# Performance work log

Measured on AMD Instinct MI355X. Metric: run time of the kernel, lower is better.

## Reference

```python
"""One inference step of a hybrid decoder trunk (DEPTH layers) for two request groups sharing one set of weights.

Each layer: RMSNorm -> ONE combined input projection whose columns are partitioned into
  GLA branch   (q, k, v, SiLU gate path, rank-16 forget-gate code)
  RetNet branch (q, k, v, SiLU gate path)
  two per-channel merge-gate logits (one per branch).
GLA: gated linear attention with data-dependent per-key-channel decay alpha = sigmoid(.)^(1/16).
RetNet: retention with per-head fixed decay gamma_h = 1 - 2^(-5-h) and rotary phase on q/k.
Both run in chunkwise-recurrent form (per-token causal recurrence S_t = diag(a_t) S_{t-1} + k_t v_t^T, o_t = q_t S_t).
Branch outputs: per-head RMSNorm, times SiLU gate, merged by sigmoid gates, ONE output projection, residual add.
Then a per-layer input embedding: h += sigmoid(RMSNorm(h) W_pg) * (p[i] W_pp). Final RMSNorm.

Inputs:
  x_prompt (BATCH, SEQ, D_MODEL), x_sample (DEC_BATCH, DEC_SEQ, D_MODEL)
  state_gla (DEPTH, DEC_BATCH, GLA_HEADS, GLA_DK, GLA_DV)  recurrent GLA state after PAST_LEN tokens
  state_ret (DEPTH, DEC_BATCH, RET_HEADS, RET_DK, RET_DV)  recurrent retention state after PAST_LEN tokens
  p_prompt (DEPTH, BATCH, SEQ, PLE_DIM), p_sample (DEPTH, DEC_BATCH, DEC_SEQ, PLE_DIM)
  weights (stacked over DEPTH) and final norm gain.
Outputs tuple:
  (y_prompt (BATCH, SEQ, D_MODEL),
   y_sample (DEC_BATCH, DEC_SEQ, D_MODEL),
   new_state_gla_prompt (DEPTH, BATCH, GLA_HEADS, GLA_DK, GLA_DV),
   new_state_ret_prompt (DEPTH, BATCH, RET_HEADS, RET_DK, RET_DV),
   new_state_gla_sample (DEPTH, DEC_BATCH, GLA_HEADS, GLA_DK, GLA_DV),
   new_state_ret_sample (DEPTH, DEC_BATCH, RET_HEADS, RET_DK, RET_DV))
"""
import jax, jax.numpy as jnp
from jax import lax
import numpy as np

D_MODEL = 2048
BATCH = 4
SEQ = 2048
DEPTH = 1
DEC_BATCH = 128
DEC_SEQ = 1
PAST_LEN = 16384

PLE_DIM = 256
GLA_HEADS = 4
GLA_DK = D_MODEL // 2 // GLA_HEADS
GLA_DV = D_MODEL // GLA_HEADS
GLA_RANK = 16
GLA_TAU = 16.0
RET_HEADS = 8
RET_DK = D_MODEL // RET_HEADS
RET_DV = D_MODEL // RET_HEADS
ROPE_BASE = 10000.0
CHUNK = 64
EPS = 1e-6

GLA_QK = GLA_HEADS * GLA_DK
GLA_V = GLA_HEADS * GLA_DV
RET_QK = RET_HEADS * RET_DK
RET_V = RET_HEADS * RET_DV
IN_SPLITS = (GLA_QK, GLA_QK, GLA_V, GLA_V, GLA_RANK, RET_QK, RET_QK, RET_V, RET_V, D_MODEL, D_MODEL)
N_IN = GLA_QK * 2 + GLA_V * 2 + GLA_RANK + RET_QK * 2 + RET_V * 2 + D_MODEL * 2


def rmsnorm(x, g=None):
    xf = x.astype(jnp.float32)
    y = xf * lax.rsqrt(jnp.mean(xf * xf, axis=-1, keepdims=True) + EPS)
    if g is not None:
        y = y * g.astype(jnp.float32)
    return y.astype(x.dtype)


def rotary(x, pos):
    half = x.shape[-1] // 2
    inv = 1.0 / (ROPE_BASE ** jnp.linspace(0.0, 1.0, half, dtype=jnp.float32))
    ang = pos[:, None] * inv[None, :]
    cos = jnp.cos(ang)[None, :, None, :]
    sin = jnp.sin(ang)[None, :, None, :]
    xf = x.astype(jnp.float32)
    x1, x2 = xf[..., :half], xf[..., half:]
    return jnp.concatenate([x1 * cos - x2 * sin, x1 * sin + x2 * cos], axis=-1).astype(x.dtype)


def chunked_linear_recurrence(q, k, v, log_a, state):
    """Per-token recurrence S_t = diag(exp(log_a_t)) S_{t-1} + k_t v_t^T, o_t = q_t^T S_t,
    evaluated block-wise (blocks of CHUNK positions) with a scan over blocks.
    q, k: (B, L, H, dk); v: (B, L, H, dv); log_a: (B, L, H, dk) or (B, L, H, 1) (scalar per head);
    state: (B, H, dk, dv). Returns o (B, L, H, dv) and the final state."""
    B, L, H, dk = q.shape
    dv = v.shape[-1]
    da = log_a.shape[-1]
    c = min(CHUNK, L)
    n = -(-L // c)
    pad = n * c - L

    def blocks(t):
        t = jnp.pad(t.astype(jnp.float32), ((0, 0), (0, pad), (0, 0), (0, 0)))
        return t.reshape(B, n, c, H, t.shape[-1]).transpose(1, 0, 3, 2, 4)

    qs, ks, vs, als = blocks(q), blocks(k), blocks(v), blocks(log_a)
    causal = jnp.tril(jnp.ones((c, c), dtype=bool))

    def step(S, blk):
        qc, kc, vc, ac = blk
        b = jnp.cumsum(ac, axis=2)
        diff = jnp.where(causal[:, :, None], b[:, :, :, None, :] - b[:, :, None, :, :], -jnp.inf)
        decay = jnp.exp(diff)
        if da == 1:
            A = jnp.einsum('bhtk,bhsk->bhts', qc, kc) * decay[..., 0]
        else:
            A = jnp.einsum('bhtk,bhsk,bhtsk->bhts', qc, kc, decay)
        o = (jnp.einsum('bhtk,bhkv->bhtv', qc * jnp.exp(b), S)
             + jnp.einsum('bhts,bhsv->bhtv', A, vc))
        b_last = b[:, :, -1:, :]
        S = (jnp.exp(b_last[:, :, 0, :, None]) * S
             + jnp.einsum('bhsk,bhsv->bhkv', kc * jnp.exp(b_last - b), vc))
        return S, o

    S, o = lax.scan(step, state.astype(jnp.float32), (qs, ks, vs, als))
    o = o.transpose(1, 0, 3, 2, 4).reshape(B, n * c, H, dv)[:, :L]
    return o.astype(v.dtype), S.astype(state.dtype)


def hybrid_layer(x, p, pos, st_gla, st_ret, norm_mix, w_in, w_gla_up, b_gla, gla_norm,
                 w_out, norm_ple, w_ple_gate, w_ple_proj):
    B, L, _ = x.shape
    u = rmsnorm(x, norm_mix)
    z = u @ w_in
    offs = np.cumsum(IN_SPLITS)[:-1].tolist()
    q_a, k_a, v_a, g_a, r_a, q_b, k_b, v_b, g_b, m_a, m_b = jnp.split(z, offs, axis=-1)

    q_a = q_a.reshape(B, L, GLA_HEADS, GLA_DK) * (GLA_DK ** -0.5)
    k_a = k_a.reshape(B, L, GLA_HEADS, GLA_DK)
    v_a = v_a.reshape(B, L, GLA_HEADS, GLA_DV)
    log_alpha = jax.nn.log_sigmoid((r_a @ w_gla_up + b_gla).astype(jnp.float32)) / GLA_TAU
    log_alpha = log_alpha.reshape(B, L, GLA_HEADS, GLA_DK)
    o_a, new_gla = chunked_linear_recurrence(q_a, k_a, v_a, log_alpha, st_gla)
    o_a = rmsnorm(o_a, gla_norm).reshape(B, L, GLA_V) * jax.nn.silu(g_a)

    q_b = rotary(q_b.reshape(B, L, RET_HEADS, RET_DK), pos)
    k_b = rotary(k_b.reshape(B, L, RET_HEADS, RET_DK), pos) * (RET_DK ** -0.5)
    v_b = v_b.reshape(B, L, RET_HEADS, RET_DV)
    log_gamma = jnp.log(1.0 - jnp.exp2(-5.0 - jnp.arange(RET_HEADS, dtype=jnp.float32)))
    log_g = jnp.broadcast_to(log_gamma[None, None, :, None], (B, L, RET_HEADS, 1))
    o_b, new_ret = chunked_linear_recurrence(q_b, k_b, v_b, log_g, st_ret)
    o_b = rmsnorm(o_b).reshape(B, L, RET_V) * jax.nn.silu(g_b)

    merged = jax.nn.sigmoid(m_a) * o_a + jax.nn.sigmoid(m_b) * o_b
    h = x + merged @ w_out

    gate = jax.nn.sigmoid(rmsnorm(h, norm_ple) @ w_ple_gate)
    h = h + gate * (p @ w_ple_proj)
    return h, new_gla, new_ret


def setup_inputs(seed: int = 0) -> dict:
    key = jax.random.key(seed)
    ks = jax.random.split(key, 16)

    def nrm(k, shape, s):
        return jax.random.normal(k, shape, jnp.float32) * s

    return {
        'x_prompt': nrm(ks[0], (BATCH, SEQ, D_MODEL), 1.0),
        'x_sample': nrm(ks[1], (DEC_BATCH, DEC_SEQ, D_MODEL), 1.0),
        'state_gla': nrm(ks[2], (DEPTH, DEC_BATCH, GLA_HEADS, GLA_DK, GLA_DV), 0.5),
        'state_ret': nrm(ks[3], (DEPTH, DEC_BATCH, RET_HEADS, RET_DK, RET_DV), 0.5),
        'p_prompt': nrm(ks[4], (DEPTH, BATCH, SEQ, PLE_DIM), 1.0),
        'p_sample': nrm(ks[5], (DEPTH, DEC_BATCH, DEC_SEQ, PLE_DIM), 1.0),
        'norm_mix': 1.0 + nrm(ks[6], (DEPTH, D_MODEL), 0.02),
        'w_in': nrm(ks[7], (DEPTH, D_MODEL, N_IN), D_MODEL ** -0.5),
        'w_gla_up': nrm(ks[8], (DEPTH, GLA_RANK, GLA_QK), GLA_RANK ** -0.5),
        'b_gla': nrm(ks[9], (DEPTH, GLA_QK), 0.1),
        'gla_norm': 1.0 + nrm(ks[10], (DEPTH, GLA_DV), 0.02),
        'w_out': nrm(ks[11], (DEPTH, D_MODEL, D_MODEL), D_MODEL ** -0.5),
        'norm_ple': 1.0 + nrm(ks[12], (DEPTH, D_MODEL), 0.02),
        'w_ple_gate': nrm(ks[13], (DEPTH, D_MODEL, D_MODEL), D_MODEL ** -0.5),
        'w_ple_proj': nrm(ks[14], (DEPTH, PLE_DIM, D_MODEL), PLE_DIM ** -0.5),
        'norm_final': 1.0 + nrm(ks[15], (D_MODEL,), 0.02),
    }


def reference(x_prompt, x_sample, state_gla, state_ret, p_prompt, p_sample, norm_mix, w_in,
              w_gla_up, b_gla, gla_norm, w_out, norm_ple, w_ple_gate, w_ple_proj, norm_final):
    Bp, Lp, _ = x_prompt.shape
    Bs, Ls, _ = x_sample.shape
    pos_prompt = jnp.arange(Lp, dtype=jnp.float32)
    pos_sample = PAST_LEN + jnp.arange(Ls, dtype=jnp.float32)
    hp, hs = x_prompt, x_sample
    gla_p, ret_p, gla_s, ret_s = [], [], [], []
    for i in range(DEPTH):
        lw = (norm_mix[i], w_in[i], w_gla_up[i], b_gla[i], gla_norm[i], w_out[i],
              norm_ple[i], w_ple_gate[i], w_ple_proj[i])
        z_gla = jnp.zeros((Bp, GLA_HEADS, GLA_DK, GLA_DV), x_prompt.dtype)
        z_ret = jnp.zeros((Bp, RET_HEADS, RET_DK, RET_DV), x_prompt.dtype)
        hp, sg, sr = hybrid_layer(hp, p_prompt[i], pos_prompt, z_gla, z_ret, *lw)
        gla_p.append(sg)
        ret_p.append(sr)
        hs, sg, sr = hybrid_layer(hs, p_sample[i], pos_sample, state_gla[i], state_ret[i], *lw)
        gla_s.append(sg)
        ret_s.append(sr)
    y_prompt = rmsnorm(hp, norm_final)
    y_sample = rmsnorm(hs, norm_final)
    return (y_prompt, y_sample, jnp.stack(gla_p), jnp.stack(ret_p), jnp.stack(gla_s), jnp.stack(ret_s))
```

## Files before the change

### kernel.hip

```cpp
#include <hip/hip_runtime.h>
#include <cstdio>
#include <cstdint>
namespace pg8 {
#define PG8_LAS __attribute__((address_space(3)))
typedef unsigned short bf16_t;
typedef short bf16x8 __attribute__((ext_vector_type(8)));
typedef float f32x4 __attribute__((ext_vector_type(4)));
typedef unsigned u32x4 __attribute__((ext_vector_type(4)));
constexpr int BM = 256, BK = 64, HALF = 128, HTB = HALF * BK * 2  , STAGE_BYTES = 8 * HTB, NXCD = 8, WGM = 8;

__host__ __device__ __forceinline__ int lds_byte(int r, int c) { const int st = (r >> 4) * 2 + (c >> 5), rr = r & 15, cc = c & 31, ob = rr * 64 + cc * 2; return st * 1024 + (ob ^ (((ob >> 9) & 1) << 5)); }
__host__ __device__ __forceinline__ void stage_rc(int b, int& R, int& C) { const int st = b / 1024, sb = b % 1024, swz = sb ^ (((sb >> 9) & 1) << 5); R = (st >> 1) * 16 + swz / 64; C = (st & 1) * 32 + (swz % 64) / 2; }
__host__ __device__ __forceinline__ int perm32(int rho) { const int n = rho >> 4, i = rho & 15; return 8 * (i >> 2) + 4 * n + (i & 3); }

struct Unit { int pm, pn, k0, nt, kind; };
struct Gemm { const bf16_t* A; const bf16_t* Bt; int M, N, K; };

struct StaticOrder {
    int nM, nN, nwg, G, c;
    __host__ __device__ void init(int M, int N, int G_, int c_) { nM = M / BM; nN = N / BM; nwg = nM * nN; G = G_; c = c_; }
    __host__ __device__ bool next(int i, Unit& u) const {
        const long L = (long)i * G + c; if (L >= nwg) return false;
        int wgid = (int)L; { const int q = nwg / NXCD, r = nwg % NXCD, xcd = wgid % NXCD, off = wgid / NXCD; wgid = (xcd < r ? xcd * (q + 1) : r * (q + 1) + (xcd - r) * q) + off; }
        const int nig = WGM * nN, gid = wgid / nig, fm = gid * WGM, gsz = (nM - fm) < WGM ? (nM - fm) : WGM;
        u.pm = fm + ((wgid % nig) % gsz); u.pn = (wgid % nig) / gsz; u.k0 = 0; u.nt = 0; u.kind = 0; return true;
    }
    __device__ __forceinline__ void a_ready(const Unit&) const {}
    __device__ __forceinline__ void done(const Unit&) const {}
};
struct SplitOrder {
    int nM, nN, nwg, G, c, npre, nsplit, ntk, prekind;
    __host__ __device__ void init(int nM_, int nN_, int ntk_, int nsplit_, int prekind_, int G_, int c_) { nM = nM_; nN = nN_; nwg = nM * nN; G = G_; c = c_; nsplit = nsplit_; npre = nN_ * nsplit_; ntk = ntk_; prekind = prekind_; }
    __host__ __device__ bool next(int i, Unit& u) const {
        const long L = (long)i * G + c; if (L >= npre + nwg) return false;
        if (L < npre) { const int s = (int)L; u.pm = nM; u.pn = s % nN; const int ks = s / nN; u.nt = ntk / nsplit; u.k0 = ks * u.nt; u.kind = prekind; return true; }
        int wgid = (int)(L - npre); { const int q = nwg / NXCD, r = nwg % NXCD, xcd = wgid % NXCD, off = wgid / NXCD; wgid = (xcd < r ? xcd * (q + 1) : r * (q + 1) + (xcd - r) * q) + off; }
        const int nig = WGM * nN, gid = wgid / nig, fm = gid * WGM, gsz = (nM - fm) < WGM ? (nM - fm) : WGM;
        u.pm = fm + ((wgid % nig) % gsz); u.pn = (wgid % nig) / gsz; u.k0 = 0; u.nt = ntk; u.kind = 0; return true;
    }
    __device__ __forceinline__ void a_ready(const Unit&) const {}
    __device__ __forceinline__ void done(const Unit&) const {}
};

__device__ __forceinline__ unsigned cvt_pk_bf16(float lo, float hi) { unsigned r; asm volatile("v_cvt_pk_bf16_f32 %0, %1, %2" : "=v"(r) : "v"(lo), "v"(hi)); return r; }
template <class Epi, class Sched, bool ALIGN_EPI = false, bool SP2 = false>
__device__ __forceinline__ void gemm_phase(PG8_LAS unsigned char* lds, const Gemm g, const Sched& S, const Epi& E) {
    const int tid = threadIdx.x, wid = __builtin_amdgcn_readfirstlane(tid >> 6), lane = tid & 63, wr = wid >> 2, wc = wid & 3, fr = lane & 15, fq = lane >> 4;
    const int K = g.K;
    unsigned voffA[2], voffB[2];
#pragma unroll
    for (int i = 0; i < 2; ++i) { int R, C; stage_rc(tid * 16 + i * 8192, R, C); const int Rb = Epi::PERM ? ((R & ~31) + perm32(R & 31)) : R;
        voffA[i] = (unsigned)(R * K + C) * 2u; voffB[i] = (unsigned)(Rb * K + C) * 2u; }
    const size_t kstep = (size_t)(BK * 2);
    const size_t hstep = (size_t)HALF * K * 2;
    const size_t tstep = 2 * hstep;
    const unsigned ldsw = (unsigned)wid * 1024u;
    const int aoff = lds_byte(wr * 64 + fr, fq * 8), boff = lds_byte(wc * 32 + fr, fq * 8);
#define PG8_SA(b, h) (((b) * 2 + (h)) * HTB)
#define PG8_SB(b, h) ((4 + (b) * 2 + (h)) * HTB)
#define PG8_STAGE(bufoff, gbase, voff) do { _Pragma("unroll") for (int _i = 0; _i < 2; ++_i) \
        __builtin_amdgcn_global_load_lds((const unsigned*)((const char*)(gbase) + (voff)[_i]), (PG8_LAS unsigned*)(lds + (bufoff) + ldsw + _i * 8192), 16, 0, 0); } while (0)
#define PG8_LDA(dst, b, h) do { _Pragma("unroll") for (int m = 0; m < 4; ++m) _Pragma("unroll") for (int k = 0; k < 2; ++k) dst[m][k] = *(const PG8_LAS bf16x8*)(lds + PG8_SA(b, h) + aoff + m * 2048 + k * 1024); } while (0)
#define PG8_LDB(dst, b, h) do { _Pragma("unroll") for (int n = 0; n < 2; ++n) _Pragma("unroll") for (int k = 0; k < 2; ++k) dst[n][k] = *(const PG8_LAS bf16x8*)(lds + PG8_SB(b, h) + boff + n * 2048 + k * 1024); } while (0)
#define PG8_MMA(ai, bj, At, Bt) do { __builtin_amdgcn_s_setprio(1); _Pragma("unroll") for (int m = 0; m < 4; ++m) _Pragma("unroll") for (int n = 0; n < 2; ++n) _Pragma("unroll") for (int k = 0; k < 2; ++k) \
        acc[ai][bj][m][n] = __builtin_amdgcn_mfma_f32_16x16x32_bf16(Bt[n][k], At[m][k], acc[ai][bj][m][n], 0, 0, 0); __builtin_amdgcn_s_setprio(0); } while (0)
#define PG8_WAIT_V(n) asm volatile("s_waitcnt vmcnt(" #n ")" ::: "memory")
#define PG8_WAIT_L(n) asm volatile("s_waitcnt lgkmcnt(" #n ")" ::: "memory")
#define PG8_BAR __builtin_amdgcn_s_barrier()
#define PG8_SCHED __builtin_amdgcn_sched_barrier(0)
    Unit cur, nxt; int ui = 0;
    if (!S.next(0, cur)) return;
    f32x4 acc[2][2][4][2];
#pragma unroll
    for (int a = 0; a < 2; ++a)
#pragma unroll
        for (int b = 0; b < 2; ++b)
#pragma unroll
            for (int m = 0; m < 4; ++m)
#pragma unroll
                for (int n = 0; n < 2; ++n) acc[a][b][m][n] = (f32x4){0.f, 0.f, 0.f, 0.f};
    bf16x8 At[4][2], B0[2][2], B1[2][2];
    const char* cA = (const char*)g.A + (size_t)cur.pm * tstep + (size_t)cur.k0 * kstep; const char* cB = (const char*)g.Bt + (size_t)cur.pn * tstep + (size_t)cur.k0 * kstep;
    S.a_ready(cur);
    if constexpr (SP2) {
        PG8_STAGE(PG8_SB(0, 0), cB, voffB); PG8_STAGE(PG8_SB(0, 1), cB + hstep, voffB); PG8_STAGE(PG8_SA(0, 0), cA, voffA); PG8_STAGE(PG8_SA(0, 1), cA + hstep, voffA);
        if (wr == 1) PG8_BAR;
        PG8_WAIT_V(2); PG8_BAR;
        PG8_STAGE(PG8_SB(1, 0), cB + kstep, voffB); PG8_STAGE(PG8_SA(1, 0), cA + kstep, voffA); PG8_STAGE(PG8_SB(1, 1), cB + hstep + kstep, voffB);
        PG8_WAIT_V(6); PG8_BAR;
    } else {
        PG8_STAGE(PG8_SB(0, 0), cB, voffB); PG8_STAGE(PG8_SA(0, 0), cA, voffA); PG8_STAGE(PG8_SB(0, 1), cB + hstep, voffB); PG8_STAGE(PG8_SA(0, 1), cA + hstep, voffA);
        if (wr == 1) PG8_BAR;
        PG8_WAIT_V(4); PG8_BAR;
        PG8_STAGE(PG8_SB(1, 0), cB + kstep, voffB); PG8_STAGE(PG8_SA(1, 0), cA + kstep, voffA); PG8_STAGE(PG8_SB(1, 1), cB + hstep + kstep, voffB);
        PG8_WAIT_V(6); PG8_BAR;
    }
    for (;;) {
        const bool has_next = S.next(ui + 1, nxt);
        const char* nA = has_next ? (const char*)g.A + (size_t)nxt.pm * tstep + (size_t)nxt.k0 * kstep : cA; const char* nB = has_next ? (const char*)g.Bt + (size_t)nxt.pn * tstep + (size_t)nxt.k0 * kstep : cB;
        const int nt = cur.nt;
        for (int t = 0; t < nt; t += 2) {
            const bool last = (t == nt - 2);
            const char* a1 = cA + (size_t)(t + 1) * kstep;
            const char* a2 = last ? nA : cA + (size_t)(t + 2) * kstep; const char* b2 = last ? nB : cB + (size_t)(t + 2) * kstep;
            const char* a3 = a2 + kstep; const char* b3 = b2 + kstep;
            if (last && has_next) S.a_ready(nxt);
            if constexpr (SP2) {
            PG8_LDB(B0, 0, 0); PG8_LDB(B1, 0, 1); PG8_SCHED; PG8_LDA(At, 0, 0); PG8_STAGE(PG8_SA(1, 1), a1 + hstep, voffA);
            PG8_WAIT_V(8); PG8_WAIT_L(0); PG8_BAR; PG8_MMA(0, 0, At, B0); PG8_MMA(0, 1, At, B1); PG8_BAR; PG8_SCHED;
            PG8_LDA(At, 0, 1); PG8_STAGE(PG8_SB(0, 0), b2, voffB); PG8_STAGE(PG8_SB(0, 1), b2 + hstep, voffB); PG8_STAGE(PG8_SA(0, 0), a2, voffA);
            PG8_WAIT_V(8); PG8_WAIT_L(0); PG8_BAR; PG8_MMA(1, 0, At, B0); PG8_MMA(1, 1, At, B1); PG8_BAR; PG8_SCHED;
            PG8_LDB(B0, 1, 0); PG8_LDB(B1, 1, 1); PG8_SCHED; PG8_LDA(At, 1, 0); PG8_STAGE(PG8_SA(0, 1), a2 + hstep, voffA);
            PG8_WAIT_V(8); PG8_WAIT_L(0); PG8_BAR; PG8_MMA(0, 0, At, B0); PG8_MMA(0, 1, At, B1); PG8_BAR; PG8_SCHED;
            PG8_LDA(At, 1, 1); PG8_STAGE(PG8_SB(1, 0), b3, voffB); PG8_STAGE(PG8_SB(1, 1), b3 + hstep, voffB); PG8_STAGE(PG8_SA(1, 0), a3, voffA);
            PG8_WAIT_V(8); PG8_WAIT_L(0); PG8_BAR; PG8_MMA(1, 0, At, B0); PG8_MMA(1, 1, At, B1); PG8_BAR; PG8_SCHED;
            } else {
            PG8_LDB(B0, 0, 0); PG8_SCHED; PG8_LDA(At, 0, 0); PG8_STAGE(PG8_SA(1, 1), a1 + hstep, voffA);
            PG8_WAIT_L(8); PG8_BAR; PG8_WAIT_L(0); PG8_MMA(0, 0, At, B0); PG8_BAR; PG8_SCHED;
            PG8_LDB(B1, 0, 1); PG8_STAGE(PG8_SB(0, 0), b2, voffB);
            PG8_BAR; PG8_WAIT_L(0); PG8_MMA(0, 1, At, B1); PG8_BAR;
            PG8_LDA(At, 0, 1); PG8_STAGE(PG8_SA(0, 0), a2, voffA);
            PG8_BAR; PG8_WAIT_L(0); PG8_MMA(1, 0, At, B0); PG8_BAR; PG8_SCHED;
            PG8_STAGE(PG8_SB(0, 1), b2 + hstep, voffB);
            PG8_WAIT_V(6); PG8_BAR; PG8_MMA(1, 1, At, B1); PG8_BAR;
            PG8_LDB(B0, 1, 0); PG8_SCHED; PG8_LDA(At, 1, 0); PG8_STAGE(PG8_SA(0, 1), a2 + hstep, voffA);
            PG8_WAIT_L(8); PG8_BAR; PG8_WAIT_L(0); PG8_MMA(0, 0, At, B0); PG8_BAR; PG8_SCHED;
            PG8_LDB(B1, 1, 1); PG8_STAGE(PG8_SB(1, 0), b3, voffB);
            PG8_BAR; PG8_WAIT_L(0); PG8_MMA(0, 1, At, B1); PG8_BAR;
            PG8_LDA(At, 1, 1); PG8_STAGE(PG8_SA(1, 0), a3, voffA);
            PG8_BAR; PG8_WAIT_L(0); PG8_MMA(1, 0, At, B0); PG8_BAR; PG8_SCHED;
            PG8_STAGE(PG8_SB(1, 1), b3 + hstep, voffB);
            PG8_WAIT_V(6); PG8_BAR; PG8_MMA(1, 1, At, B1); PG8_BAR;
            }
        }
        if constexpr (ALIGN_EPI) { if (wr == 0) PG8_BAR; }
        if constexpr (!Epi::AFTER_DRAIN) { E(acc, cur, wr, wc, fr, fq); S.done(cur); }
        if (!has_next) break;
#pragma unroll
        for (int a = 0; a < 2; ++a)
#pragma unroll
            for (int b = 0; b < 2; ++b)
#pragma unroll
                for (int m = 0; m < 4; ++m)
#pragma unroll
                    for (int n = 0; n < 2; ++n) acc[a][b][m][n] = (f32x4){0.f, 0.f, 0.f, 0.f};
        cur = nxt; cA = nA; cB = nB; ++ui;
        if constexpr (ALIGN_EPI) { if (wr == 1) PG8_BAR; }
    }
    PG8_WAIT_V(0);
    if constexpr (!ALIGN_EPI) { if (wr == 0) PG8_BAR; }
    PG8_BAR;
    if constexpr (Epi::AFTER_DRAIN) { E.fused(acc, cur, wr, wc, fr, fq, lds, wid, lane); S.done(cur); }
#undef PG8_SA
#undef PG8_SB
#undef PG8_STAGE
#undef PG8_LDA
#undef PG8_LDB
#undef PG8_MMA
#undef PG8_WAIT_V
#undef PG8_WAIT_L
#undef PG8_BAR
#undef PG8_SCHED
}
}
namespace pg8 {
struct EpiZ {
    static constexpr bool PERM = true, AFTER_DRAIN = false;
    bf16_t* O; int ldc; float* slab; const float* EB; const float* COS; const float* SIN;
    __device__ __forceinline__ void operator()(const f32x4 (&acc)[2][2][4][2], const Unit& u, int wr, int wc, int fr, int fq) const {
        const int row0 = u.pm * BM + wr * 64 + fr, col0 = u.pn * BM + wc * 32 + 8 * fq;
        if (u.kind == 1) { const int ks = u.k0 / u.nt;
#pragma unroll
            for (int m = 0; m < 4; ++m) { float* sp = slab + (size_t)(ks * 128 + wr * 64 + m * 16 + fr) * ldc + col0;
#pragma unroll
                for (int bj = 0; bj < 2; ++bj) { *(f32x4*)(sp + bj * HALF) = acc[0][bj][m][0]; *(f32x4*)(sp + bj * HALF + 4) = acc[0][bj][m][1]; } }
            return; }
        const int pn = u.pn;
        if (pn < 8) {
            const bool isq = pn < 4; const int ch0 = col0 - (isq ? 0 : 1024);
#pragma unroll
            for (int ai = 0; ai < 2; ++ai)
#pragma unroll
                for (int m = 0; m < 4; ++m) { const int r = row0 + ai * HALF + m * 16; bf16_t* rowp = O + (size_t)r * ldc + col0; const float* ebp = EB + (size_t)r * 1024 + ch0;
#pragma unroll
                    for (int bj = 0; bj < 2; ++bj) { const f32x4 b0 = *(const f32x4*)(ebp + bj * HALF), b1 = *(const f32x4*)(ebp + bj * HALF + 4); f32x4 v0 = acc[ai][bj][m][0], v1 = acc[ai][bj][m][1];
#pragma unroll
                        for (int e = 0; e < 4; ++e) { v0[e] *= isq ? 0.0625f * __expf(b0[e]) : __expf(-b0[e]); v1[e] *= isq ? 0.0625f * __expf(b1[e]) : __expf(-b1[e]); }
                        u32x4 w; w.x = cvt_pk_bf16(v0[0], v0[1]); w.y = cvt_pk_bf16(v0[2], v0[3]); w.z = cvt_pk_bf16(v1[0], v1[1]); w.w = cvt_pk_bf16(v1[2], v1[3]);
                        *(u32x4*)(rowp + bj * HALF) = w; } }
            return; }
        if (pn >= 24 && pn < 40) {
            const bool isq = pn < 32; const int h = isq ? pn - 24 : pn - 32; const int i0 = wc * 32 + 8 * fq;
            const float lg = __logf(1.0f - exp2f(-5.0f - (float)h));
#pragma unroll
            for (int ai = 0; ai < 2; ++ai)
#pragma unroll
                for (int m = 0; m < 4; ++m) { const int r = row0 + ai * HALF + m * 16; bf16_t* rowp = O + (size_t)r * ldc + col0; const int pos = r & 2047; const float t1 = (float)((r & 63) + 1);
                    const float sc = isq ? __expf(lg * t1) : 0.0625f * __expf(-lg * t1);
                    const float* cp = COS + pos * 128 + i0; const float* sp = SIN + pos * 128 + i0;
                    const f32x4 c0 = *(const f32x4*)cp, c1 = *(const f32x4*)(cp + 4), s0 = *(const f32x4*)sp, s1 = *(const f32x4*)(sp + 4);
                    const f32x4 a0 = acc[ai][0][m][0], a1 = acc[ai][0][m][1], b0 = acc[ai][1][m][0], b1 = acc[ai][1][m][1];
                    const f32x4 y00 = (a0 * c0 - b0 * s0) * sc, y01 = (a1 * c1 - b1 * s1) * sc, y10 = (a0 * s0 + b0 * c0) * sc, y11 = (a1 * s1 + b1 * c1) * sc;
                    u32x4 w; w.x = cvt_pk_bf16(y00[0], y00[1]); w.y = cvt_pk_bf16(y00[2], y00[3]); w.z = cvt_pk_bf16(y01[0], y01[1]); w.w = cvt_pk_bf16(y01[2], y01[3]);
                    *(u32x4*)rowp = w;
                    w.x = cvt_pk_bf16(y10[0], y10[1]); w.y = cvt_pk_bf16(y10[2], y10[3]); w.z = cvt_pk_bf16(y11[0], y11[1]); w.w = cvt_pk_bf16(y11[2], y11[3]);
                    *(u32x4*)(rowp + HALF) = w; }
            return; }
#pragma unroll
        for (int ai = 0; ai < 2; ++ai)
#pragma unroll
            for (int m = 0; m < 4; ++m) { bf16_t* rowp = O + (size_t)(row0 + ai * HALF + m * 16) * ldc + col0;
#pragma unroll
                for (int bj = 0; bj < 2; ++bj) { const f32x4 v0 = acc[ai][bj][m][0], v1 = acc[ai][bj][m][1];
                    u32x4 w; w.x = cvt_pk_bf16(v0[0], v0[1]); w.y = cvt_pk_bf16(v0[2], v0[3]); w.z = cvt_pk_bf16(v1[0], v1[1]); w.w = cvt_pk_bf16(v1[2], v1[3]);
                    *(u32x4*)(rowp + bj * HALF) = w; } }
    }
};
struct EpiResid {
    static constexpr bool PERM = false, AFTER_DRAIN = false;
    const float* xp; const float* xs; float* H; float* slab;
    __device__ __forceinline__ void operator()(const f32x4 (&acc)[2][2][4][2], const Unit& u, int wr, int wc, int fr, int fq) const {
        const int row0 = u.pm * BM + wr * 64 + fr, col0 = u.pn * BM + wc * 32 + 4 * fq;
        if (u.kind == 1) { const int ks = u.k0 / u.nt;
#pragma unroll
            for (int m = 0; m < 4; ++m) { float* sp = slab + (size_t)(ks * 128 + wr * 64 + m * 16 + fr) * 2048 + col0;
#pragma unroll
                for (int bj = 0; bj < 2; ++bj)
#pragma unroll
                    for (int n = 0; n < 2; ++n) *(f32x4*)(sp + bj * HALF + n * 16) = acc[0][bj][m][n]; }
            return; }
#pragma unroll
        for (int ai = 0; ai < 2; ++ai)
#pragma unroll
            for (int m = 0; m < 4; ++m) { const int r = row0 + ai * HALF + m * 16;
                const float* xr = r < 8192 ? xp + (size_t)r * 2048 : xs + (size_t)(r - 8192) * 2048; const bool real = r < 8320;
                float* hp = H + (size_t)r * 2048 + col0;
#pragma unroll
                for (int bj = 0; bj < 2; ++bj)
#pragma unroll
                    for (int n = 0; n < 2; ++n) { f32x4 xv = (f32x4){0.f, 0.f, 0.f, 0.f}; if (real) xv = *(const f32x4*)(xr + col0 + bj * HALF + n * 16);
                        *(f32x4*)(hp + bj * HALF + n * 16) = acc[ai][bj][m][n] + xv; } }
    }
};
struct EpiF32 {
    static constexpr bool PERM = false, AFTER_DRAIN = false;
    float* C;
    __device__ __forceinline__ void operator()(const f32x4 (&acc)[2][2][4][2], const Unit& u, int wr, int wc, int fr, int fq) const {
        const int row0 = u.pm * BM + wr * 64 + fr, col0 = u.pn * BM + wc * 32 + 4 * fq;
#pragma unroll
        for (int ai = 0; ai < 2; ++ai)
#pragma unroll
            for (int m = 0; m < 4; ++m) { float* cp = C + (size_t)(row0 + ai * HALF + m * 16) * 2048 + col0;
#pragma unroll
                for (int bj = 0; bj < 2; ++bj)
#pragma unroll
                    for (int n = 0; n < 2; ++n) *(f32x4*)(cp + bj * HALF + n * 16) = acc[ai][bj][m][n]; }
    }
};
struct EpiGate {
    static constexpr bool PERM = false, AFTER_DRAIN = false;
    const float* H; const float* PP; float* out; float* slab;
    __device__ __forceinline__ void operator()(const f32x4 (&acc)[2][2][4][2], const Unit& u, int wr, int wc, int fr, int fq) const {
        const int row0 = u.pm * BM + wr * 64 + fr, col0 = u.pn * BM + wc * 32 + 4 * fq;
        if (u.kind == 1) { const int ks = u.k0 / u.nt;
#pragma unroll
            for (int m = 0; m < 4; ++m) { float* sp = slab + (size_t)(ks * 128 + wr * 64 + m * 16 + fr) * 2048 + col0;
#pragma unroll
                for (int bj = 0; bj < 2; ++bj)
#pragma unroll
                    for (int n = 0; n < 2; ++n) *(f32x4*)(sp + bj * HALF + n * 16) = acc[0][bj][m][n]; }
            return; }
#pragma unroll
        for (int ai = 0; ai < 2; ++ai)
#pragma unroll
            for (int m = 0; m < 4; ++m) { const int r = row0 + ai * HALF + m * 16; if (r < 8320) { const size_t off = (size_t)r * 2048 + col0;
#pragma unroll
                for (int bj = 0; bj < 2; ++bj)
#pragma unroll
                    for (int n = 0; n < 2; ++n) { const f32x4 hv = *(const f32x4*)(H + off + bj * HALF + n * 16), pv = *(const f32x4*)(PP + off + bj * HALF + n * 16), a = acc[ai][bj][m][n]; f32x4 o;
#pragma unroll
                        for (int e = 0; e < 4; ++e) o[e] = hv[e] + pv[e] / (1.f + __expf(-a[e]));
                        *(f32x4*)(out + off + bj * HALF + n * 16) = o; } } }
    }
};
}
constexpr int NWAVES = 8;
#ifndef MK_N_LAUNCHES
#define MK_N_LAUNCHES 1
#endif
constexpr int N_LAUNCHES = MK_N_LAUNCHES;
constexpr int PER_PHASE = 9;
constexpr int PROBE_PHASE = -1;
constexpr int REP0 = 1, REP1 = 1, REP3A = 1, REP3B = 1, REP4 = 1, REP5 = 1, REP6 = 1, REP7 = 1;
constexpr int DM = 2048, MP = 8192, MS = 128, MR = 8320, MPAD = 8448, SEQ = 2048;
constexpr int NIN = 18448, NZ = 18432, PLE = 256;
constexpr int ZQA = 0, ZKA = 1024, ZVA = 2048, ZGA = 4096, ZQB = 6144, ZKB = 8192, ZVB = 10240, ZGB = 12288, ZMA = 14336, ZMB = 16384;
constexpr int SRC_RA = 6144;
constexpr float EPS = 1e-6f;
constexpr size_t MiB = 1u << 20;
constexpr size_t WS_CTL = 0, CTL_ZERO_BYTES = 64 * 1024;
constexpr size_t WS_WIN = 1 * MiB;
constexpr size_t WS_WOUT = 73 * MiB;
constexpr size_t WS_WGATE = 81 * MiB;
constexpr size_t WS_WPP = 89 * MiB;
constexpr size_t WS_U = 90 * MiB;
constexpr size_t WS_PB = 123 * MiB;
constexpr size_t WS_RA = 128 * MiB;
constexpr size_t WS_COS = 129 * MiB;
constexpr size_t WS_SIN = 130 * MiB + 65536;
constexpr size_t WS_DLAST = 132 * MiB;
constexpr size_t WS_Z = 133 * MiB;
constexpr size_t WS_OA = 430 * MiB;
constexpr size_t WS_OB = 496 * MiB;
constexpr size_t WS_MERGED = 562 * MiB;
constexpr size_t WS_H = 595 * MiB;
constexpr size_t WS_PP = 661 * MiB;
constexpr size_t WS_HN = 727 * MiB;
constexpr size_t WS_ZSLAB = 760 * MiB;
constexpr size_t WS_SLAB2 = 832 * MiB;
constexpr size_t WS_EB = 840 * MiB;
constexpr size_t WS_END = 872 * MiB;
constexpr int NSPLIT = 8;
static_assert(WS_Z + (size_t)MPAD * NZ * 2 <= WS_OA && WS_WIN + (size_t)NZ * DM * 2 <= WS_WOUT, "ws map");
constexpr size_t OUT_Y = 0, OUT_GLA_P = (size_t)MR * DM, OUT_RET_P = OUT_GLA_P + 2097152, OUT_GLA_S = OUT_RET_P + 2097152, OUT_RET_S = OUT_GLA_S + 67108864, OUT_END = OUT_RET_S + 67108864;
constexpr int CW_BAR = 4096;
constexpr int RING_OFF = 0, RING_BYTES = 131072;
constexpr int LDS_BYTES = 160 * 1024;
constexpr int MISC_OFF = LDS_BYTES - 256;
#define GAS __attribute__((address_space(1)))
#define LAS __attribute__((address_space(3)))
typedef unsigned short bf16;
typedef unsigned v4u __attribute__((ext_vector_type(4)));
typedef unsigned v2u __attribute__((ext_vector_type(2)));
typedef float f32x4 __attribute__((ext_vector_type(4)));
typedef short bf16x8 __attribute__((ext_vector_type(8)));
typedef GAS unsigned gu32;
#define LDS_WAIT() asm volatile("s_waitcnt lgkmcnt(0)" ::: "memory")
__device__ __forceinline__ unsigned f2bf(float f) { unsigned u = __builtin_bit_cast(unsigned, f); return (u + 0x7fffu + ((u >> 16) & 1u)) >> 16; }
__device__ __forceinline__ unsigned pk2(float lo, float hi) { return f2bf(lo) | (f2bf(hi) << 16); }
__device__ __forceinline__ float bf2f(unsigned b) { return __builtin_bit_cast(float, b << 16); }
__device__ __forceinline__ float bflo(unsigned w) { return __builtin_bit_cast(float, w << 16); }
__device__ __forceinline__ float bfhi(unsigned w) { return __builtin_bit_cast(float, w & 0xffff0000u); }
__device__ __forceinline__ float sigm(float x) { return 1.f / (1.f + __expf(-x)); }
__device__ __forceinline__ float log_sigmoid(float x) { return fminf(x, 0.f) - log1pf(expf(-fabsf(x))); }
__device__ __forceinline__ float wave_sum(float v) {
#pragma unroll
    for (int o = 1; o < 64; o <<= 1) v += __shfl_xor(v, o);
    return v;
}
#define XB_SPIN_CAP_OVERRIDE 1
#define XB_TMO      128
#define XB_XCNT(j)  (256  + 64 * (j))
#define XB_XSUB(j)  (1280 + 64 * (j))
#define XB_XGEN(j)  (2304 + 64 * (j))
#define XB_TOP      3328
#define XB_TOPGEN   3392
#define XCD_BAR_WORDS 3456
#define XB_SPIN_CAP (1u << 23)

__device__ __forceinline__ unsigned xb_ld(unsigned* p)              { return __hip_atomic_load(p, __ATOMIC_RELAXED, __HIP_MEMORY_SCOPE_AGENT); }
__device__ __forceinline__ unsigned xb_add(unsigned* p, unsigned v) { return __hip_atomic_fetch_add(p, v, __ATOMIC_RELAXED, __HIP_MEMORY_SCOPE_AGENT); }
__device__ __forceinline__ unsigned xb_xcc_id() { return (unsigned)__builtin_amdgcn_s_getreg((3 << 11) | 20) & 0xFu; }
#define XB_SPIN(cond, bar) do { unsigned _sp = 0; while (cond) { __builtin_amdgcn_s_sleep(1); \
    if ((++_sp & 255u) == 0u) { if (xb_ld(&(bar)[XB_TMO])) break; if (_sp > XB_SPIN_CAP) { atomicAdd(&(bar)[XB_TMO], 1u); break; } } } } while (0)

struct XcdBarrier {
    unsigned* bar; unsigned x;
    volatile LAS unsigned* st;
};

__device__ __forceinline__ XcdBarrier xcd_barrier_post(unsigned* bar, volatile LAS unsigned* st) {
    XcdBarrier b; b.bar = bar; b.x = xb_xcc_id(); b.st = st;
    if (threadIdx.x == 0) (void)xb_add(&bar[XB_XCNT(b.x)], 1u);
    return b;
}
__device__ __forceinline__ void xcd_barrier_complete(unsigned* bar, unsigned x, unsigned& nloc, unsigned& nx) {
    const unsigned G = gridDim.x * gridDim.y * gridDim.z;
    unsigned sum, cnt, mine, sp = 0u;
    for (;;) {
        sum = 0u; cnt = 0u; mine = 0u;
#pragma unroll
        for (unsigned j = 0; j < 16; ++j) { const unsigned c = xb_ld(&bar[XB_XCNT(j)]); sum += c; cnt += (c > 0u) ? 1u : 0u; mine = (j == x) ? c : mine; }
        if (sum == G) break;
        __builtin_amdgcn_s_sleep(1);
        if ((++sp & 255u) == 0u) { if (xb_ld(&bar[XB_TMO])) break; if (sp > XB_SPIN_CAP) { atomicAdd(&bar[XB_TMO], 1u); break; } }
    }
    nloc = mine > 0u ? mine : 1u; nx = cnt > 0u ? cnt : 1u;
}

__device__ __forceinline__ void xcd_barrier(const XcdBarrier& b) {
    asm volatile("s_waitcnt vmcnt(0)" ::: "memory");
    __syncthreads();
    if (threadIdx.x == 0) {
        unsigned* bar = b.bar;
        __builtin_amdgcn_s_waitcnt(0);
        unsigned nloc = b.st[0], nx = b.st[1];
        if (nloc == 0u) { xcd_barrier_complete(bar, b.x, nloc, nx); b.st[0] = nloc; b.st[1] = nx; }
        const unsigned old = xb_add(&bar[XB_XSUB(b.x)], 1u);
        const unsigned gen = old / nloc;
        if (old + 1u == (gen + 1u) * nloc) {
            __builtin_amdgcn_fence(__ATOMIC_RELEASE, "agent");
            asm volatile("s_waitcnt vmcnt(0)" ::: "memory");
            const unsigned og = xb_add(&bar[XB_TOP], 1u);
            const unsigned tg = og / nx;
            if (og + 1u == (tg + 1u) * nx) xb_add(&bar[XB_TOPGEN], 1u);
            else XB_SPIN(xb_ld(&bar[XB_TOPGEN]) == tg, bar);
            __builtin_amdgcn_fence(__ATOMIC_ACQUIRE, "agent");
            xb_add(&bar[XB_XGEN(b.x)], 1u);
            asm volatile("s_waitcnt vmcnt(0)" ::: "memory");
        } else {
            XB_SPIN(xb_ld(&bar[XB_XGEN(b.x)]) == gen, bar);
            __builtin_amdgcn_fence(__ATOMIC_ACQUIRE, "agent");
            asm volatile("s_waitcnt vmcnt(0)" ::: "memory");
        }
    }
    __syncthreads();
}
struct Args { const float* in[16]; float* out; unsigned char* ws; int ph_lo, ph_hi, li, pad; };
enum { I_XP = 0, I_XS, I_SGLA, I_SRET, I_PP, I_PS, I_NMIX, I_WIN, I_WUP, I_BGLA, I_GNORM, I_WOUT, I_NPLE, I_WGATE, I_WPP, I_NFIN };

__device__ __forceinline__ void p0_transpose_item(const float* W, int K, int Nsrc, int nblk, bf16* WT, LAS float* scr, int item, int lane, int gap_at) {
    const int kb = item / nblk, nb = item % nblk, k0 = 64 * kb, n0 = 32 * nb, ns = n0 + (n0 >= gap_at ? 16 : 0);
#pragma unroll 8
    for (int i = 0; i < 32; ++i) { const int kk = 2 * i + (lane >> 5); scr[kk * 33 + (lane & 31)] = W[(size_t)(k0 + kk) * Nsrc + ns + (lane & 31)]; }
    LDS_WAIT(); asm volatile("" ::: "memory");
    const int c = lane & 7;
#pragma unroll
    for (int j = 0; j < 4; ++j) { const int n = (lane >> 3) + 8 * j; const LAS float* s = scr + (8 * c) * 33 + n;
        v4u o; o.x = pk2(s[0 * 33], s[1 * 33]); o.y = pk2(s[2 * 33], s[3 * 33]); o.z = pk2(s[4 * 33], s[5 * 33]); o.w = pk2(s[6 * 33], s[7 * 33]);
        *(GAS v4u*)(WT + (size_t)(n0 + n) * K + k0 + 8 * c) = o; }
    LDS_WAIT(); asm volatile("" ::: "memory");
}
__device__ __forceinline__ const float* xrow_ptr(const Args& a, int r) { return r < MP ? a.in[I_XP] + (size_t)r * DM : a.in[I_XS] + (size_t)(r - MP) * DM; }

__device__ __forceinline__ void p0_rows(const Args& a, int gw, int NGW, int lane) {
    unsigned char* ws = a.ws;
    {
        const float* g = a.in[I_NMIX]; const float* wr = a.in[I_WIN] + SRC_RA; bf16* U = (bf16*)(ws + WS_U); float* RA = (float*)(ws + WS_RA);
        for (int rp = gw; rp < MR / 2; rp += NGW) {
            const int r0 = 2 * rp;
            const f32x4* x0 = (const f32x4*)xrow_ptr(a, r0) + lane; const f32x4* x1 = (const f32x4*)xrow_ptr(a, r0 + 1) + lane;
            f32x4 v0[8], v1[8]; float s0 = 0.f, s1 = 0.f;
#pragma unroll
            for (int j = 0; j < 8; ++j) { v0[j] = x0[64 * j]; v1[j] = x1[64 * j];
                s0 += (v0[j].x * v0[j].x + v0[j].y * v0[j].y) + (v0[j].z * v0[j].z + v0[j].w * v0[j].w);
                s1 += (v1[j].x * v1[j].x + v1[j].y * v1[j].y) + (v1[j].z * v1[j].z + v1[j].w * v1[j].w); }
            const float rs0 = rsqrtf(wave_sum(s0) * (1.f / DM) + EPS), rs1 = rsqrtf(wave_sum(s1) * (1.f / DM) + EPS);
            float acc0[16], acc1[16];
#pragma unroll
            for (int q = 0; q < 16; ++q) { acc0[q] = 0.f; acc1[q] = 0.f; }
            unsigned long long* o0 = (unsigned long long*)(U + (size_t)r0 * DM) + lane; unsigned long long* o1 = (unsigned long long*)(U + (size_t)(r0 + 1) * DM) + lane;
#pragma unroll
            for (int j = 0; j < 8; ++j) {
                const f32x4 gv = *((const f32x4*)g + lane + 64 * j);
                f32x4 u0 = v0[j] * rs0 * gv, u1 = v1[j] * rs1 * gv;
                o0[64 * j] = (unsigned long long)pk2(u0.x, u0.y) | ((unsigned long long)pk2(u0.z, u0.w) << 32);
                o1[64 * j] = (unsigned long long)pk2(u1.x, u1.y) | ((unsigned long long)pk2(u1.z, u1.w) << 32);
#pragma unroll
                for (int e = 0; e < 4; ++e) { const int k = 256 * j + 4 * lane + e; const f32x4* wp = (const f32x4*)(wr + (size_t)k * NIN);
#pragma unroll
                    for (int q4 = 0; q4 < 4; ++q4) { const f32x4 w = wp[q4];
#pragma unroll
                        for (int t = 0; t < 4; ++t) { acc0[q4 * 4 + t] += u0[e] * w[t]; acc1[q4 * 4 + t] += u1[e] * w[t]; } } }
            }
#pragma unroll
            for (int q = 0; q < 16; ++q) { acc0[q] = wave_sum(acc0[q]); acc1[q] = wave_sum(acc1[q]); }
            if (lane < 16) { float s = 0.f, t = 0.f;
#pragma unroll
                for (int q = 0; q < 16; ++q) { s = (lane == q) ? acc0[q] : s; t = (lane == q) ? acc1[q] : t; }
                RA[(size_t)r0 * 16 + lane] = s; RA[(size_t)(r0 + 1) * 16 + lane] = t; }
        }
    }
    {
        bf16* PB = (bf16*)(ws + WS_PB); const int tid = gw * 64 + lane, NT = NGW * 64;
        for (int i = tid; i < MR * (PLE / 4); i += NT) { const int r = i / (PLE / 4), c4 = i % (PLE / 4);
            const float* src = r < MP ? a.in[I_PP] + (size_t)r * PLE : a.in[I_PS] + (size_t)(r - MP) * PLE;
            const f32x4 v = *((const f32x4*)src + c4);
            *((unsigned long long*)(PB + (size_t)r * PLE) + c4) = (unsigned long long)pk2(v.x, v.y) | ((unsigned long long)pk2(v.z, v.w) << 32); }
        float* CT = (float*)(ws + WS_COS); float* ST = (float*)(ws + WS_SIN);
        for (int i = tid; i < 2049 * 128; i += NT) { const int pr = i >> 7, ii = i & 127; const float pos = pr == 2048 ? 16384.f : (float)pr;
            const float e = (float)ii / 127.0f; const float inv = 1.0f / powf(10000.0f, e); const float ang = pos * inv;
            const double rev = (double)ang * 0.15915494309189533577; const float fr = (float)(rev - __builtin_rint(rev));
            CT[i] = __builtin_amdgcn_cosf(fr); ST[i] = __builtin_amdgcn_sinf(fr); }
    }
}
__device__ __forceinline__ void p1_prep(const Args& a, LAS unsigned char* lds, int vcu, int G, int gw, int NGW, int tid, int wave, int lane) {
    unsigned char* ws = a.ws;
    {
        const float* RA = (const float*)(ws + WS_RA); float* EB = (float*)(ws + WS_EB); float* DL = (float*)(ws + WS_DLAST); const float* wup = a.in[I_WUP]; const float* bg = a.in[I_BGLA];
        for (int it = vcu; it < 256; it += G) { const int g = it >> 1, c = (it & 1) * 512 + tid;
            float w[16];
#pragma unroll
            for (int j = 0; j < 16; ++j) w[j] = wup[j * 1024 + c];
            const float bias = bg[c]; float bc = 0.f;
#pragma unroll 4
            for (int t = 0; t < 64; ++t) { const int row = g * 64 + t; const float* ra = RA + (size_t)row * 16; float x = bias;
#pragma unroll
                for (int j = 0; j < 16; ++j) x += ra[j] * w[j];
                bc += (fminf(x, 0.f) - __logf(1.0f + __expf(-fabsf(x)))) * (1.f / 16.f);
                EB[(size_t)row * 1024 + c] = bc; }
            DL[(size_t)g * 1024 + c] = __expf(bc); }
    }
    LAS float* scr = (LAS float*)(lds + RING_OFF + wave * 16384);
    constexpr int I_IN = (DM / 64) * (NZ / 32), I_O = (DM / 64) * (DM / 32), I_G = I_O, I_P = (PLE / 64) * (DM / 32);
    constexpr int NITEMS = I_IN + I_O + I_G + I_P;
    for (int it = gw; it < NITEMS; it += NGW) {
        int r = it;
        if (r < I_IN) { p0_transpose_item(a.in[I_WIN], DM, NIN, NZ / 32, (bf16*)(ws + WS_WIN), scr, r, lane, SRC_RA); continue; } r -= I_IN;
        if (r < I_O) { p0_transpose_item(a.in[I_WOUT], DM, DM, DM / 32, (bf16*)(ws + WS_WOUT), scr, r, lane, 1 << 30); continue; } r -= I_O;
        if (r < I_G) { p0_transpose_item(a.in[I_WGATE], DM, DM, DM / 32, (bf16*)(ws + WS_WGATE), scr, r, lane, 1 << 30); continue; } r -= I_G;
        p0_transpose_item(a.in[I_WPP], PLE, DM, DM / 32, (bf16*)(ws + WS_WPP), scr, r, lane, 1 << 30);
    }
}
constexpr int QS_STR = 528, KT_STR = 144;
constexpr int R_QS = 0, R_KS = 33792, R_KT = 67584, R_VT = 104448, R_AS = 113664, R_ST = 122880, R_END = 156672;
static_assert(R_END <= MISC_OFF, "recurrence LDS map");
__device__ __forceinline__ bf16x8 ldfrag(const LAS unsigned char* p) { return *(const LAS bf16x8*)p; }
__device__ __forceinline__ void p3_recurrence(const Args& a, LAS unsigned char* lds, int vcu, int G, int tid, int wave, int lane) {
    unsigned char* ws = a.ws; const bf16* Z = (const bf16*)(ws + WS_Z); const float* DL = (const float*)(ws + WS_DLAST);
    const int fr = lane & 15, fq = lane >> 4;
    for (int item = vcu; item < 256; item += G) {
        const bool gla = item < 128; const int it = gla ? item : item - 128;
        const int b = it >> 5, h = gla ? (it >> 3) & 3 : (it >> 2) & 7, ds = gla ? it & 7 : it & 3;
        const int dv = gla ? 512 : 256, nh = gla ? 4 : 8;
        const int cq = (gla ? ZQA : ZQB) + h * 256, ck = (gla ? ZKA : ZKB) + h * 256, cv = (gla ? ZVA : ZVB) + h * dv + ds * 64;
        float* O = (float*)(ws + (gla ? WS_OA : WS_OB)); const int ocol = h * dv + ds * 64;
        const float lgam = logf(1.0f - exp2f(-5.0f - (float)h)); const float dret = expf(64.f * lgam);
        f32x4 sacc[2][4];
#pragma unroll
        for (int ci = 0; ci < 2; ++ci)
#pragma unroll
            for (int di = 0; di < 4; ++di) sacc[ci][di] = (f32x4){0.f, 0.f, 0.f, 0.f};
        for (int i = tid; i < 33792 / 16; i += 512) *(LAS v4u*)(lds + R_ST + i * 16) = (v4u){0u, 0u, 0u, 0u};
        for (int n = 0; n < 32; ++n) {
            const int r0 = b * SEQ + n * 64;
#pragma unroll
            for (int i = 0; i < 4; ++i) { const int p = tid + 512 * i, row = p >> 5, pc = p & 31;
                const v4u vq = *(const v4u*)(Z + (size_t)(r0 + row) * NZ + cq + pc * 8), vk = *(const v4u*)(Z + (size_t)(r0 + row) * NZ + ck + pc * 8);
                *(LAS v4u*)(lds + R_QS + row * QS_STR + pc * 16) = vq; *(LAS v4u*)(lds + R_KS + row * QS_STR + pc * 16) = vk; }
#pragma unroll
            for (int i = 0; i < 4; ++i) { const int p = tid + 512 * i, s = p & 63, pc = p >> 6;
                const v4u vk = *(const v4u*)(Z + (size_t)(r0 + s) * NZ + ck + pc * 8);
                LAS unsigned short* kt = (LAS unsigned short*)(lds + R_KT + (pc * 8) * KT_STR + s * 2);
                kt[0 * (KT_STR / 2)] = (unsigned short)vk.x; kt[1 * (KT_STR / 2)] = (unsigned short)(vk.x >> 16); kt[2 * (KT_STR / 2)] = (unsigned short)vk.y; kt[3 * (KT_STR / 2)] = (unsigned short)(vk.y >> 16);
                kt[4 * (KT_STR / 2)] = (unsigned short)vk.z; kt[5 * (KT_STR / 2)] = (unsigned short)(vk.z >> 16); kt[6 * (KT_STR / 2)] = (unsigned short)vk.w; kt[7 * (KT_STR / 2)] = (unsigned short)(vk.w >> 16); }
            { const int s = tid & 63, pc = tid >> 6;
                const v4u vv = *(const v4u*)(Z + (size_t)(r0 + s) * NZ + cv + pc * 8);
                LAS unsigned short* vt = (LAS unsigned short*)(lds + R_VT + (pc * 8) * KT_STR + s * 2);
                vt[0 * (KT_STR / 2)] = (unsigned short)vv.x; vt[1 * (KT_STR / 2)] = (unsigned short)(vv.x >> 16); vt[2 * (KT_STR / 2)] = (unsigned short)vv.y; vt[3 * (KT_STR / 2)] = (unsigned short)(vv.y >> 16);
                vt[4 * (KT_STR / 2)] = (unsigned short)vv.z; vt[5 * (KT_STR / 2)] = (unsigned short)(vv.z >> 16); vt[6 * (KT_STR / 2)] = (unsigned short)vv.w; vt[7 * (KT_STR / 2)] = (unsigned short)(vv.w >> 16); }
            __syncthreads();
            { const int ti = wave >> 1;
#pragma unroll
                for (int sj = 0; sj < 2; ++sj) { const int si = 2 * (wave & 1) + sj; f32x4 acc = (f32x4){0.f, 0.f, 0.f, 0.f};
#pragma unroll
                    for (int kk = 0; kk < 8; ++kk) { const bf16x8 af = ldfrag(lds + R_QS + (ti * 16 + fr) * QS_STR + (kk * 32 + fq * 8) * 2), bfm = ldfrag(lds + R_KS + (si * 16 + fr) * QS_STR + (kk * 32 + fq * 8) * 2);
                        acc = __builtin_amdgcn_mfma_f32_16x16x32_bf16(af, bfm, acc, 0, 0, 0); }
                    const int s = si * 16 + fr;
#pragma unroll
                    for (int e = 0; e < 4; ++e) { const int t = ti * 16 + fq * 4 + e; const float v = (s <= t) ? acc[e] : 0.f;
                        *(LAS unsigned short*)(lds + R_AS + t * KT_STR + s * 2) = (unsigned short)f2bf(v); } } }
            __syncthreads();
            { const int ti = wave >> 1;
#pragma unroll
                for (int dj = 0; dj < 2; ++dj) { const int di = 2 * (wave & 1) + dj; f32x4 acc = (f32x4){0.f, 0.f, 0.f, 0.f};
#pragma unroll
                    for (int kk = 0; kk < 8; ++kk) { const bf16x8 af = ldfrag(lds + R_QS + (ti * 16 + fr) * QS_STR + (kk * 32 + fq * 8) * 2), bfm = ldfrag(lds + R_ST + (di * 16 + fr) * QS_STR + (kk * 32 + fq * 8) * 2);
                        acc = __builtin_amdgcn_mfma_f32_16x16x32_bf16(af, bfm, acc, 0, 0, 0); }
#pragma unroll
                    for (int kk = 0; kk < 2; ++kk) { const bf16x8 af = ldfrag(lds + R_AS + (ti * 16 + fr) * KT_STR + (kk * 32 + fq * 8) * 2), bfm = ldfrag(lds + R_VT + (di * 16 + fr) * KT_STR + (kk * 32 + fq * 8) * 2);
                        acc = __builtin_amdgcn_mfma_f32_16x16x32_bf16(af, bfm, acc, 0, 0, 0); }
#pragma unroll
                    for (int e = 0; e < 4; ++e) O[(size_t)(r0 + ti * 16 + fq * 4 + e) * DM + ocol + di * 16 + fr] = acc[e]; } }
#pragma unroll
            for (int ci = 0; ci < 2; ++ci) { const int ct = 2 * wave + ci;
#pragma unroll
                for (int kk = 0; kk < 2; ++kk) { const bf16x8 af = ldfrag(lds + R_KT + (ct * 16 + fr) * KT_STR + (kk * 32 + fq * 8) * 2);
#pragma unroll
                    for (int di = 0; di < 4; ++di) { const bf16x8 bfm = ldfrag(lds + R_VT + (di * 16 + fr) * KT_STR + (kk * 32 + fq * 8) * 2);
                        sacc[ci][di] = __builtin_amdgcn_mfma_f32_16x16x32_bf16(af, bfm, sacc[ci][di], 0, 0, 0); } } }
            __syncthreads();
#pragma unroll
            for (int ci = 0; ci < 2; ++ci) { const int c0 = (2 * wave + ci) * 16 + fq * 4; f32x4 dl;
                if (gla) dl = *(const f32x4*)(DL + (size_t)(b * 32 + n) * 1024 + h * 256 + c0); else dl = (f32x4){dret, dret, dret, dret};
#pragma unroll
                for (int di = 0; di < 4; ++di) { sacc[ci][di] = sacc[ci][di] * dl; const f32x4 v = sacc[ci][di];
                    v2u w; w.x = pk2(v[0], v[1]); w.y = pk2(v[2], v[3]);
                    *(LAS v2u*)(lds + R_ST + (di * 16 + fr) * QS_STR + c0 * 2) = w; } }
            __syncthreads();
        }
        float* SO = a.out + (gla ? OUT_GLA_P : OUT_RET_P) + (size_t)(b * nh + h) * 256 * dv + ds * 64;
#pragma unroll
        for (int ci = 0; ci < 2; ++ci)
#pragma unroll
            for (int di = 0; di < 4; ++di)
#pragma unroll
                for (int e = 0; e < 4; ++e) SO[(size_t)((2 * wave + ci) * 16 + fq * 4 + e) * dv + di * 16 + fr] = sacc[ci][di][e];
    }
}

__device__ __forceinline__ float slab_sum(const float* SL, int ld, int b, int col) { float s = 0.f;
#pragma unroll
    for (int ks = 0; ks < NSPLIT; ++ks) s += SL[(size_t)(ks * 128 + b) * ld + col];
    return s; }
__device__ __forceinline__ f32x4 slab_sum4(const float* SL, int ld, int b, int col) { f32x4 s = (f32x4){0.f, 0.f, 0.f, 0.f};
#pragma unroll
    for (int ks = 0; ks < NSPLIT; ++ks) s += *(const f32x4*)(SL + (size_t)(ks * 128 + b) * ld + col);
    return s; }
__device__ __forceinline__ void p3_decode(const Args& a, LAS unsigned char* lds, int vcu, int G, int tid) {
    unsigned char* ws = a.ws; const float* ZS = (const float*)(ws + WS_ZSLAB); const float* RA = (const float*)(ws + WS_RA); const float* CT = (const float*)(ws + WS_COS) + 2048 * 128; const float* ST = (const float*)(ws + WS_SIN) + 2048 * 128;
    const float* sgla = a.in[I_SGLA]; const float* sret = a.in[I_SRET];
    asm volatile("" : "+s"(sgla), "+s"(sret));
    LAS float* sa = (LAS float*)lds; LAS float* sq = sa + 256; LAS float* sk = sq + 256; LAS float* red = sk + 256;
    for (int item = vcu; item < 1536; item += G) {
        const bool gla = item < 512; const int it = gla ? item : item - 512;
        const int b = gla ? it >> 2 : it >> 3, h = gla ? it & 3 : it & 7, row = MP + b;
        __syncthreads();
        if (gla) { const int c = h * 256 + (tid & 255);
            if (tid < 256) { float x = a.in[I_BGLA][c];
#pragma unroll
                for (int j = 0; j < 16; ++j) x += RA[(size_t)row * 16 + j] * a.in[I_WUP][j * 1024 + c];
                sa[tid] = expf(log_sigmoid(x) * (1.f / 16.f)); sq[tid] = slab_sum(ZS, NZ, b, ZQA + c) * 0.0625f; }
            else sk[tid - 256] = slab_sum(ZS, NZ, b, ZKA + c); }
        else { const int wh = tid >> 7, i = tid & 127;
            red[tid] = slab_sum(ZS, NZ, b, (wh < 2 ? ZQB : ZKB) + h * 256 + (wh & 1) * 128 + i);
            __syncthreads();
            if (tid < 128) { const float cs = CT[i], sn = ST[i]; const float qa = red[i], qb = red[128 + i], ka = red[256 + i], kb = red[384 + i];
                sq[i] = qa * cs - qb * sn; sq[i + 128] = qa * sn + qb * cs; sk[i] = (ka * cs - kb * sn) * 0.0625f; sk[i + 128] = (ka * sn + kb * cs) * 0.0625f; } }
        __syncthreads();
        const int dv = gla ? 512 : 256, ngrp = gla ? 4 : 8, rows = gla ? 64 : 32, dg = gla ? (tid & 127) : (tid & 63), cg = gla ? (tid >> 7) : (tid >> 6);
        const float gam = 1.0f - exp2f(-5.0f - (float)h);
        const f32x4 v4 = slab_sum4(ZS, NZ, b, (gla ? ZVA + h * 512 : ZVB + h * 256) + 4 * dg);
        const size_t sbase = (size_t)(b * (gla ? 4 : 8) + h) * 256 * dv + 4 * dg;
        const float* Sin = (gla ? sgla : sret) + sbase; float* Sout = a.out + (gla ? OUT_GLA_S : OUT_RET_S) + sbase;
        f32x4 oacc = (f32x4){0.f, 0.f, 0.f, 0.f};
        for (int c0 = cg * rows; c0 < (cg + 1) * rows; c0 += 8) {
            f32x4 sv[8];
#pragma unroll
            for (int u = 0; u < 8; ++u) sv[u] = *(const f32x4*)(Sin + (size_t)(c0 + u) * dv);
#pragma unroll
            for (int u = 0; u < 8; ++u) { const int c = c0 + u; const float ac = gla ? sa[c] : gam; const f32x4 sn = sv[u] * ac + v4 * sk[c];
                *(f32x4*)(Sout + (size_t)c * dv) = sn; oacc += sn * sq[c]; }
        }
        __syncthreads();
        *(LAS f32x4*)(red + cg * 512 + 4 * dg) = oacc;
        __syncthreads();
        if (tid < dv / 4) { f32x4 s = (f32x4){0.f, 0.f, 0.f, 0.f};
            for (int g = 0; g < ngrp; ++g) s += *(LAS f32x4*)(red + g * 512 + 4 * tid);
            *(f32x4*)((float*)(ws + (gla ? WS_OA : WS_OB)) + (size_t)row * DM + h * dv + 4 * tid) = s; }
    }
    __syncthreads();
}

__device__ __forceinline__ void p4_merge(const Args& a, LAS unsigned char* lds, int vcu, int G, int gw, int NGW, int wave, int lane) {
    unsigned char* ws = a.ws; const bf16* Z = (const bf16*)(ws + WS_Z); const float* ZS = (const float*)(ws + WS_ZSLAB); const float* OA = (const float*)(ws + WS_OA); const float* OB = (const float*)(ws + WS_OB); bf16* MG = (bf16*)(ws + WS_MERGED);
    const float* gn = a.in[I_GNORM];
    for (int b = vcu; b < MS; b += G) { const int r = MP + b, col = 256 * wave + 4 * lane; LAS float* red = (LAS float*)lds;
        const f32x4 oa = *(const f32x4*)(OA + (size_t)r * DM + col), ob = *(const f32x4*)(OB + (size_t)r * DM + col);
        const f32x4 gav = slab_sum4(ZS, NZ, b, ZGA + col), gbv = slab_sum4(ZS, NZ, b, ZGB + col), mav = slab_sum4(ZS, NZ, b, ZMA + col), mbv = slab_sum4(ZS, NZ, b, ZMB + col);
        const float sa2 = wave_sum((oa.x * oa.x + oa.y * oa.y) + (oa.z * oa.z + oa.w * oa.w)), sb2 = wave_sum((ob.x * ob.x + ob.y * ob.y) + (ob.z * ob.z + ob.w * ob.w));
        __syncthreads(); if (lane == 0) red[wave] = sa2; __syncthreads();
        const float ra = rsqrtf((red[wave & ~1] + red[wave | 1]) * (1.f / 512.f) + EPS), rb = rsqrtf(sb2 * (1.f / 256.f) + EPS);
        const f32x4 gnv = *(const f32x4*)(gn + (col & 511)); float o[4];
#pragma unroll
        for (int e = 0; e < 4; ++e) { const float na = oa[e] * ra * gnv[e], nb = ob[e] * rb;
            o[e] = sigm(mav[e]) * (na * gav[e] * sigm(gav[e])) + sigm(mbv[e]) * (nb * gbv[e] * sigm(gbv[e])); }
        v2u w; w.x = pk2(o[0], o[1]); w.y = pk2(o[2], o[3]);
        *(v2u*)(MG + (size_t)r * DM + col) = w; }
    for (int r = gw; r < MP; r += NGW) {
        f32x4 oa[8], ob[8]; float sa2[8], sb2[8];
#pragma unroll
        for (int j = 0; j < 8; ++j) { oa[j] = *(const f32x4*)(OA + (size_t)r * DM + 256 * j + 4 * lane); ob[j] = *(const f32x4*)(OB + (size_t)r * DM + 256 * j + 4 * lane);
            sa2[j] = (oa[j].x * oa[j].x + oa[j].y * oa[j].y) + (oa[j].z * oa[j].z + oa[j].w * oa[j].w); sb2[j] = (ob[j].x * ob[j].x + ob[j].y * ob[j].y) + (ob[j].z * ob[j].z + ob[j].w * ob[j].w); }
        float ra[4], rb[8];
#pragma unroll
        for (int hh = 0; hh < 4; ++hh) ra[hh] = rsqrtf(wave_sum(sa2[2 * hh] + sa2[2 * hh + 1]) * (1.f / 512.f) + EPS);
#pragma unroll
        for (int hb = 0; hb < 8; ++hb) rb[hb] = rsqrtf(wave_sum(sb2[hb]) * (1.f / 256.f) + EPS);
        const bf16* zr = Z + (size_t)r * NZ;
#pragma unroll
        for (int j = 0; j < 8; ++j) { const int col = 256 * j + 4 * lane;
            const v2u ga = *(const v2u*)(zr + ZGA + col), gb = *(const v2u*)(zr + ZGB + col), ma = *(const v2u*)(zr + ZMA + col), mb = *(const v2u*)(zr + ZMB + col);
            const f32x4 gnv = *(const f32x4*)(gn + (col & 511));
            const float gav[4] = {bflo(ga.x), bfhi(ga.x), bflo(ga.y), bfhi(ga.y)}, gbv[4] = {bflo(gb.x), bfhi(gb.x), bflo(gb.y), bfhi(gb.y)};
            const float mav[4] = {bflo(ma.x), bfhi(ma.x), bflo(ma.y), bfhi(ma.y)}, mbv[4] = {bflo(mb.x), bfhi(mb.x), bflo(mb.y), bfhi(mb.y)};
            float o[4];
#pragma unroll
            for (int e = 0; e < 4; ++e) { const float na = oa[j][e] * ra[j >> 1] * gnv[e], nb = ob[j][e] * rb[j];
                o[e] = sigm(mav[e]) * (na * gav[e] * sigm(gav[e])) + sigm(mbv[e]) * (nb * gbv[e] * sigm(gbv[e])); }
            v2u w; w.x = pk2(o[0], o[1]); w.y = pk2(o[2], o[3]);
            *(v2u*)(MG + (size_t)r * DM + col) = w; }
    }
}
__device__ __forceinline__ float block_sum8(LAS float* red, float v, int wave, int lane) { v = wave_sum(v); __syncthreads(); if (lane == 0) red[wave] = v; __syncthreads();
    float s = 0.f;
#pragma unroll
    for (int w = 0; w < 8; ++w) s += red[w];
    return s; }
__device__ __forceinline__ void p6_norm_bf16(const Args& a, LAS unsigned char* lds, int vcu, int G, int gw, int NGW, int wave, int lane) {
    unsigned char* ws = a.ws; float* H = (float*)(ws + WS_H); const float* SL = (const float*)(ws + WS_SLAB2); bf16* HN = (bf16*)(ws + WS_HN); const float* g = a.in[I_NPLE];
    for (int b = vcu; b < MS; b += G) { const int r = MP + b, col = 256 * wave + 4 * lane;
        const f32x4 v = *(const f32x4*)(a.in[I_XS] + (size_t)b * DM + col) + slab_sum4(SL, DM, b, col);
        *(f32x4*)(H + (size_t)r * DM + col) = v;
        const float rs = rsqrtf(block_sum8((LAS float*)lds, (v.x * v.x + v.y * v.y) + (v.z * v.z + v.w * v.w), wave, lane) * (1.f / DM) + EPS);
        const f32x4 u = v * rs * *(const f32x4*)(g + col);
        *(unsigned long long*)(HN + (size_t)r * DM + col) = (unsigned long long)pk2(u.x, u.y) | ((unsigned long long)pk2(u.z, u.w) << 32); }
    for (int r = gw; r < MP; r += NGW) { const f32x4* x = (const f32x4*)(H + (size_t)r * DM) + lane; f32x4 v[8]; float s = 0.f;
#pragma unroll
        for (int j = 0; j < 8; ++j) { v[j] = x[64 * j]; s += (v[j].x * v[j].x + v[j].y * v[j].y) + (v[j].z * v[j].z + v[j].w * v[j].w); }
        const float rs = rsqrtf(wave_sum(s) * (1.f / DM) + EPS);
        unsigned long long* o = (unsigned long long*)(HN + (size_t)r * DM) + lane;
#pragma unroll
        for (int j = 0; j < 8; ++j) { const f32x4 gv = *((const f32x4*)g + lane + 64 * j); const f32x4 u = v[j] * rs * gv;
            o[64 * j] = (unsigned long long)pk2(u.x, u.y) | ((unsigned long long)pk2(u.z, u.w) << 32); } }
}
__device__ __forceinline__ void p8_norm_final(const Args& a, LAS unsigned char* lds, int vcu, int G, int gw, int NGW, int wave, int lane) {
    unsigned char* ws = a.ws; const float* H = (const float*)(ws + WS_H); const float* PPb = (const float*)(ws + WS_PP); const float* SL = (const float*)(ws + WS_SLAB2); const float* g = a.in[I_NFIN]; float* Y = a.out + OUT_Y;
    for (int b = vcu; b < MS; b += G) { const int r = MP + b, col = 256 * wave + 4 * lane;
        const f32x4 lg = slab_sum4(SL, DM, b, col), hv = *(const f32x4*)(H + (size_t)r * DM + col), pv = *(const f32x4*)(PPb + (size_t)r * DM + col); f32x4 v;
#pragma unroll
        for (int e = 0; e < 4; ++e) v[e] = hv[e] + pv[e] / (1.f + __expf(-lg[e]));
        const float rs = rsqrtf(block_sum8((LAS float*)lds, (v.x * v.x + v.y * v.y) + (v.z * v.z + v.w * v.w), wave, lane) * (1.f / DM) + EPS);
        *(f32x4*)(Y + (size_t)r * DM + col) = v * rs * *(const f32x4*)(g + col); }
    for (int r = gw; r < MP; r += NGW) { f32x4* x = (f32x4*)(Y + (size_t)r * DM) + lane; f32x4 v[8]; float s = 0.f;
#pragma unroll
        for (int j = 0; j < 8; ++j) { v[j] = x[64 * j]; s += (v[j].x * v[j].x + v[j].y * v[j].y) + (v[j].z * v[j].z + v[j].w * v[j].w); }
        const float rs = rsqrtf(wave_sum(s) * (1.f / DM) + EPS);
#pragma unroll
        for (int j = 0; j < 8; ++j) { const f32x4 gv = *((const f32x4*)g + lane + 64 * j); x[64 * j] = v[j] * rs * gv; } }
}
__global__ void __launch_bounds__(NWAVES * 64, 2) fwd_kernel(Args args) {
    extern __shared__ __attribute__((aligned(16))) unsigned char lds_raw[];
    LAS unsigned char* lds = (LAS unsigned char*)lds_raw;
    const int tid = threadIdx.x, lane = tid & 63, wave = __builtin_amdgcn_readfirstlane(tid >> 6);
    const int G = gridDim.x, bx = blockIdx.x;
    const int vcu = (G % 8 == 0) ? (bx % 8) * (G / 8) + bx / 8 : bx;
    const int gw = vcu * NWAVES + wave, NGW = G * NWAVES;
    volatile LAS unsigned* MISC = (volatile LAS unsigned*)(lds + MISC_OFF);
    if (tid < 64) MISC[tid] = 0u;
    __syncthreads();
    unsigned char* ws = args.ws;
    XcdBarrier bar; bar.bar = (unsigned*)(ws + WS_CTL) + CW_BAR; bar.x = 0; bar.st = nullptr;
    if (N_LAUNCHES == 1) bar = xcd_barrier_post((unsigned*)(ws + WS_CTL) + CW_BAR, MISC + 8);
    const int lo = args.ph_lo, hi = args.ph_hi;
#define IN(k) (lo <= (k) && (k) < hi)
#define SEAM(k) do { if (N_LAUNCHES == 1 && IN(k) && IN((k) + 1)) xcd_barrier(bar); } while (0)
    if (IN(0)) p0_rows(args, gw, NGW, lane);
    SEAM(0);
    if (IN(1)) p1_prep(args, lds, vcu, G, gw, NGW, tid, wave, lane);
    SEAM(1);
    if (IN(2)) {
        pg8::Gemm g{(const pg8::bf16_t*)(ws + WS_U), (const pg8::bf16_t*)(ws + WS_WIN), MPAD, NZ, DM}; pg8::SplitOrder S; S.init(MP / 256, NZ / 256, DM / 64, NSPLIT, 1, G, bx);
        pg8::EpiZ E{(pg8::bf16_t*)(ws + WS_Z), NZ, (float*)(ws + WS_ZSLAB), (const float*)(ws + WS_EB), (const float*)(ws + WS_COS), (const float*)(ws + WS_SIN)};
        pg8::gemm_phase<pg8::EpiZ, pg8::SplitOrder, true, true>(lds + RING_OFF, g, S, E);
    }
    SEAM(2);
    if (IN(3)) { for (int rep = 0; rep < REP3A; ++rep) p3_recurrence(args, lds, vcu, G, tid, wave, lane); for (int rep = 0; rep < REP3B; ++rep) p3_decode(args, lds, vcu, G, tid); }
    SEAM(3);
    if (IN(4)) p4_merge(args, lds, vcu, G, gw, NGW, wave, lane);
    SEAM(4);
    if (IN(5)) for (int rep = 0; rep < REP5; ++rep) {
        { pg8::Gemm g{(const pg8::bf16_t*)(ws + WS_MERGED), (const pg8::bf16_t*)(ws + WS_WOUT), MPAD, DM, DM}; pg8::SplitOrder S; S.init(MP / 256, DM / 256, DM / 64, NSPLIT, 1, G, bx);
          pg8::EpiResid E{args.in[I_XP], args.in[I_XS], (float*)(ws + WS_H), (float*)(ws + WS_SLAB2)};
          pg8::gemm_phase<pg8::EpiResid, pg8::SplitOrder, true, true>(lds + RING_OFF, g, S, E); }
        { pg8::Gemm g{(const pg8::bf16_t*)(ws + WS_PB), (const pg8::bf16_t*)(ws + WS_WPP), MPAD, DM, PLE}; pg8::SplitOrder S; S.init(MP / 256, DM / 256, PLE / 64, 1, 0, G, bx);
          pg8::EpiF32 E{(float*)(ws + WS_PP)};
          pg8::gemm_phase<pg8::EpiF32, pg8::SplitOrder, true, true>(lds + RING_OFF, g, S, E); }
    }
    SEAM(5);
    if (IN(6)) for (int rep = 0; rep < REP6; ++rep) p6_norm_bf16(args, lds, vcu, G, gw, NGW, wave, lane);
    SEAM(6);
    if (IN(7)) for (int rep = 0; rep < REP7; ++rep) {
        pg8::Gemm g{(const pg8::bf16_t*)(ws + WS_HN), (const pg8::bf16_t*)(ws + WS_WGATE), MPAD, DM, DM}; pg8::SplitOrder S; S.init(MP / 256, DM / 256, DM / 64, NSPLIT, 1, G, bx);
        pg8::EpiGate E{(const float*)(ws + WS_H), (const float*)(ws + WS_PP), args.out + OUT_Y, (float*)(ws + WS_SLAB2)};
        pg8::gemm_phase<pg8::EpiGate, pg8::SplitOrder, true, true>(lds + RING_OFF, g, S, E);
    }
    SEAM(7);
    if (IN(8)) p8_norm_final(args, lds, vcu, G, gw, NGW, wave, lane);
#undef IN
#undef SEAM
}

extern "C" void kernel_launch(void* const* d_in, const int* in_sizes, int n_in, void* d_out, int out_size, void* d_ws, size_t ws_size, hipStream_t stream) {
    static int grid = 0;
    if (grid == 0) {
        if (n_in != 16 || (size_t)out_size != OUT_END || ws_size < WS_END) { fprintf(stderr, "kernel_launch: unexpected shapes: n_in %d out %d ws %zu (need out %zu ws >= %zu); nothing launched\n", n_in, out_size, ws_size, (size_t)OUT_END, (size_t)WS_END); grid = -1; return; }
        int dev = 0, cus = 0, per_cu = 0;
        if (hipGetDevice(&dev) != hipSuccess || hipDeviceGetAttribute(&cus, hipDeviceAttributeMultiprocessorCount, dev) != hipSuccess) { fprintf(stderr, "kernel_launch: device query failed\n"); grid = -1; return; }
        if (hipFuncSetAttribute((const void*)fwd_kernel, hipFuncAttributeMaxDynamicSharedMemorySize, LDS_BYTES) != hipSuccess) { fprintf(stderr, "kernel_launch: hipFuncSetAttribute(%d B LDS) failed\n", LDS_BYTES); grid = -1; return; }
        if (hipOccupancyMaxActiveBlocksPerMultiprocessor(&per_cu, (const void*)fwd_kernel, NWAVES * 64, LDS_BYTES) != hipSuccess || per_cu < 1) { fprintf(stderr, "kernel_launch: occupancy query says %d blocks/CU; nothing launched\n", per_cu); (void)hipGetLastError(); grid = -1; return; }
        grid = cus;
    }
    if (grid < 0) return;
    if (hipMemsetAsync((char*)d_ws + WS_CTL, 0, CTL_ZERO_BYTES, stream) != hipSuccess) { fprintf(stderr, "kernel_launch: memset failed\n"); return; }
    Args a{};
    for (int i = 0; i < 16; ++i) a.in[i] = (const float*)d_in[i];
    a.out = (float*)d_out; a.ws = (unsigned char*)d_ws;
    if (PROBE_PHASE >= 0) { a.ph_lo = PROBE_PHASE; a.ph_hi = PROBE_PHASE + 1; a.li = 0; hipLaunchKernelGGL(fwd_kernel, dim3(grid), dim3(NWAVES * 64), LDS_BYTES, stream, a);
        (void)hipMemsetAsync((char*)d_ws + WS_CTL, 0, CTL_ZERO_BYTES, stream); }
    for (int li = 0; li < N_LAUNCHES; ++li) {
        a.ph_lo = (N_LAUNCHES == PER_PHASE) ? li : 0; a.ph_hi = (N_LAUNCHES == PER_PHASE) ? li + 1 : PER_PHASE; a.li = li;
        hipLaunchKernelGGL(fwd_kernel, dim3(grid), dim3(NWAVES * 64), LDS_BYTES, stream, a);
        const hipError_t le = hipPeekAtLastError();
        if (le != hipSuccess) { fprintf(stderr, "kernel_launch: launch %d failed: %s\n", li, hipGetErrorName(le)); break; }
    }
}
```

Baseline: 1.549 ms.

## Fuse prompt recurrence with decode, prefetch chunks, stage weights in LDS, widen transpose tiles

```diff
diff --git a/kernel.hip b/kernel.hip
--- a/kernel.hip
+++ b/kernel.hip
@@ -420,48 +420,57 @@
 enum { I_XP = 0, I_XS, I_SGLA, I_SRET, I_PP, I_PS, I_NMIX, I_WIN, I_WUP, I_BGLA, I_GNORM, I_WOUT, I_NPLE, I_WGATE, I_WPP, I_NFIN };
 
 __device__ __forceinline__ void p0_transpose_item(const float* W, int K, int Nsrc, int nblk, bf16* WT, LAS float* scr, int item, int lane, int gap_at) {
-    const int kb = item / nblk, nb = item % nblk, k0 = 64 * kb, n0 = 32 * nb, ns = n0 + (n0 >= gap_at ? 16 : 0);
-#pragma unroll 8
-    for (int i = 0; i < 32; ++i) { const int kk = 2 * i + (lane >> 5); scr[kk * 33 + (lane & 31)] = W[(size_t)(k0 + kk) * Nsrc + ns + (lane & 31)]; }
+    const int kb = item / nblk, nb = item % nblk, k0 = 64 * kb, n0 = 64 * nb, ns = n0 + (n0 >= gap_at ? 16 : 0);
+    f32x4 v[16];
+#pragma unroll
+    for (int i = 0; i < 16; ++i) v[i] = *(const f32x4*)(W + (size_t)(k0 + 4 * i + (lane >> 4)) * Nsrc + ns + 4 * (lane & 15));
+#pragma unroll
+    for (int i = 0; i < 16; ++i) { LAS float* d = scr + (4 * i + (lane >> 4)) * 65 + 4 * (lane & 15); d[0] = v[i].x; d[1] = v[i].y; d[2] = v[i].z; d[3] = v[i].w; }
     LDS_WAIT(); asm volatile("" ::: "memory");
     const int c = lane & 7;
 #pragma unroll
-    for (int j = 0; j < 4; ++j) { const int n = (lane >> 3) + 8 * j; const LAS float* s = scr + (8 * c) * 33 + n;
-        v4u o; o.x = pk2(s[0 * 33], s[1 * 33]); o.y = pk2(s[2 * 33], s[3 * 33]); o.z = pk2(s[4 * 33], s[5 * 33]); o.w = pk2(s[6 * 33], s[7 * 33]);
+    for (int j = 0; j < 8; ++j) { const int n = (lane >> 3) + 8 * j; const LAS float* s = scr + (8 * c) * 65 + n;
+        v4u o; o.x = pk2(s[0 * 65], s[1 * 65]); o.y = pk2(s[2 * 65], s[3 * 65]); o.z = pk2(s[4 * 65], s[5 * 65]); o.w = pk2(s[6 * 65], s[7 * 65]);
         *(GAS v4u*)(WT + (size_t)(n0 + n) * K + k0 + 8 * c) = o; }
     LDS_WAIT(); asm volatile("" ::: "memory");
 }
 __device__ __forceinline__ const float* xrow_ptr(const Args& a, int r) { return r < MP ? a.in[I_XP] + (size_t)r * DM : a.in[I_XS] + (size_t)(r - MP) * DM; }
 
-__device__ __forceinline__ void p0_rows(const Args& a, int gw, int NGW, int lane) {
+__device__ __forceinline__ void p0_rows(const Args& a, LAS unsigned char* lds, int gw, int NGW, int tid, int lane) {
     unsigned char* ws = a.ws;
+    LAS float* wrt = (LAS float*)lds;
     {
-        const float* g = a.in[I_NMIX]; const float* wr = a.in[I_WIN] + SRC_RA; bf16* U = (bf16*)(ws + WS_U); float* RA = (float*)(ws + WS_RA);
+#pragma unroll
+        for (int i = 0; i < 4; ++i) { const int k = tid + 512 * i; const f32x4* wp = (const f32x4*)(a.in[I_WIN] + (size_t)k * NIN + SRC_RA);
+#pragma unroll
+            for (int q4 = 0; q4 < 4; ++q4) { const f32x4 w = wp[q4];
+#pragma unroll
+                for (int t = 0; t < 4; ++t) wrt[(q4 * 4 + t) * 2048 + k] = w[t]; } }
+        __syncthreads();
+    }
+    {
+        const float* g = a.in[I_NMIX]; bf16* U = (bf16*)(ws + WS_U); float* RA = (float*)(ws + WS_RA);
         for (int rp = gw; rp < MR / 2; rp += NGW) {
             const int r0 = 2 * rp;
             const f32x4* x0 = (const f32x4*)xrow_ptr(a, r0) + lane; const f32x4* x1 = (const f32x4*)xrow_ptr(a, r0 + 1) + lane;
-            f32x4 v0[8], v1[8]; float s0 = 0.f, s1 = 0.f;
-#pragma unroll
-            for (int j = 0; j < 8; ++j) { v0[j] = x0[64 * j]; v1[j] = x1[64 * j];
-                s0 += (v0[j].x * v0[j].x + v0[j].y * v0[j].y) + (v0[j].z * v0[j].z + v0[j].w * v0[j].w);
-                s1 += (v1[j].x * v1[j].x + v1[j].y * v1[j].y) + (v1[j].z * v1[j].z + v1[j].w * v1[j].w); }
+            float s0 = 0.f, s1 = 0.f;
+#pragma unroll
+            for (int j = 0; j < 8; ++j) { const f32x4 p = x0[64 * j], q = x1[64 * j];
+                s0 += (p.x * p.x + p.y * p.y) + (p.z * p.z + p.w * p.w); s1 += (q.x * q.x + q.y * q.y) + (q.z * q.z + q.w * q.w); }
             const float rs0 = rsqrtf(wave_sum(s0) * (1.f / DM) + EPS), rs1 = rsqrtf(wave_sum(s1) * (1.f / DM) + EPS);
             float acc0[16], acc1[16];
 #pragma unroll
             for (int q = 0; q < 16; ++q) { acc0[q] = 0.f; acc1[q] = 0.f; }
             unsigned long long* o0 = (unsigned long long*)(U + (size_t)r0 * DM) + lane; unsigned long long* o1 = (unsigned long long*)(U + (size_t)(r0 + 1) * DM) + lane;
-#pragma unroll
+#pragma unroll 1
             for (int j = 0; j < 8; ++j) {
                 const f32x4 gv = *((const f32x4*)g + lane + 64 * j);
-                f32x4 u0 = v0[j] * rs0 * gv, u1 = v1[j] * rs1 * gv;
+                const f32x4 u0 = x0[64 * j] * rs0 * gv, u1 = x1[64 * j] * rs1 * gv;
                 o0[64 * j] = (unsigned long long)pk2(u0.x, u0.y) | ((unsigned long long)pk2(u0.z, u0.w) << 32);
                 o1[64 * j] = (unsigned long long)pk2(u1.x, u1.y) | ((unsigned long long)pk2(u1.z, u1.w) << 32);
 #pragma unroll
-                for (int e = 0; e < 4; ++e) { const int k = 256 * j + 4 * lane + e; const f32x4* wp = (const f32x4*)(wr + (size_t)k * NIN);
-#pragma unroll
-                    for (int q4 = 0; q4 < 4; ++q4) { const f32x4 w = wp[q4];
-#pragma unroll
-                        for (int t = 0; t < 4; ++t) { acc0[q4 * 4 + t] += u0[e] * w[t]; acc1[q4 * 4 + t] += u1[e] * w[t]; } } }
+                for (int q = 0; q < 16; ++q) { const f32x4 w = *(const LAS f32x4*)(wrt + q * 2048 + 256 * j + 4 * lane);
+                    acc0[q] += (u0.x * w.x + u0.y * w.y) + (u0.z * w.z + u0.w * w.w); acc1[q] += (u1.x * w.x + u1.y * w.y) + (u1.z * w.z + u1.w * w.w); }
             }
 #pragma unroll
             for (int q = 0; q < 16; ++q) { acc0[q] = wave_sum(acc0[q]); acc1[q] = wave_sum(acc1[q]); }
@@ -501,21 +510,33 @@
                 EB[(size_t)row * 1024 + c] = bc; }
             DL[(size_t)g * 1024 + c] = __expf(bc); }
     }
-    LAS float* scr = (LAS float*)(lds + RING_OFF + wave * 16384);
-    constexpr int I_IN = (DM / 64) * (NZ / 32), I_O = (DM / 64) * (DM / 32), I_G = I_O, I_P = (PLE / 64) * (DM / 32);
+    {
+        f32x4* oa = (f32x4*)((float*)(ws + WS_OA) + (size_t)MP * DM); f32x4* ob = (f32x4*)((float*)(ws + WS_OB) + (size_t)MP * DM);
+        for (int i = vcu * 512 + tid; i < MS * DM / 4; i += G * 512) { oa[i] = (f32x4){0.f, 0.f, 0.f, 0.f}; ob[i] = (f32x4){0.f, 0.f, 0.f, 0.f}; }
+    }
+    LAS float* scr = (LAS float*)(lds + RING_OFF + wave * 16896);
+    constexpr int I_IN = (DM / 64) * (NZ / 64), I_O = (DM / 64) * (DM / 64), I_G = I_O, I_P = (PLE / 64) * (DM / 64);
     constexpr int NITEMS = I_IN + I_O + I_G + I_P;
     for (int it = gw; it < NITEMS; it += NGW) {
         int r = it;
-        if (r < I_IN) { p0_transpose_item(a.in[I_WIN], DM, NIN, NZ / 32, (bf16*)(ws + WS_WIN), scr, r, lane, SRC_RA); continue; } r -= I_IN;
-        if (r < I_O) { p0_transpose_item(a.in[I_WOUT], DM, DM, DM / 32, (bf16*)(ws + WS_WOUT), scr, r, lane, 1 << 30); continue; } r -= I_O;
-        if (r < I_G) { p0_transpose_item(a.in[I_WGATE], DM, DM, DM / 32, (bf16*)(ws + WS_WGATE), scr, r, lane, 1 << 30); continue; } r -= I_G;
-        p0_transpose_item(a.in[I_WPP], PLE, DM, DM / 32, (bf16*)(ws + WS_WPP), scr, r, lane, 1 << 30);
+        if (r < I_IN) { p0_transpose_item(a.in[I_WIN], DM, NIN, NZ / 64, (bf16*)(ws + WS_WIN), scr, r, lane, SRC_RA); continue; } r -= I_IN;
+        if (r < I_O) { p0_transpose_item(a.in[I_WOUT], DM, DM, DM / 64, (bf16*)(ws + WS_WOUT), scr, r, lane, 1 << 30); continue; } r -= I_O;
+        if (r < I_G) { p0_transpose_item(a.in[I_WGATE], DM, DM, DM / 64, (bf16*)(ws + WS_WGATE), scr, r, lane, 1 << 30); continue; } r -= I_G;
+        p0_transpose_item(a.in[I_WPP], PLE, DM, DM / 64, (bf16*)(ws + WS_WPP), scr, r, lane, 1 << 30);
     }
 }
 constexpr int QS_STR = 528, KT_STR = 144;
 constexpr int R_QS = 0, R_KS = 33792, R_KT = 67584, R_VT = 104448, R_AS = 113664, R_ST = 122880, R_END = 156672;
 static_assert(R_END <= MISC_OFF, "recurrence LDS map");
 __device__ __forceinline__ bf16x8 ldfrag(const LAS unsigned char* p) { return *(const LAS bf16x8*)p; }
+__device__ __forceinline__ float slab_sum(const float* SL, int ld, int b, int col) { float s = 0.f;
+#pragma unroll
+    for (int ks = 0; ks < NSPLIT; ++ks) s += SL[(size_t)(ks * 128 + b) * ld + col];
+    return s; }
+__device__ __forceinline__ f32x4 slab_sum4(const float* SL, int ld, int b, int col) { f32x4 s = (f32x4){0.f, 0.f, 0.f, 0.f};
+#pragma unroll
+    for (int ks = 0; ks < NSPLIT; ++ks) s += *(const f32x4*)(SL + (size_t)(ks * 128 + b) * ld + col);
+    return s; }
 __device__ __forceinline__ void p3_recurrence(const Args& a, LAS unsigned char* lds, int vcu, int G, int tid, int wave, int lane) {
     unsigned char* ws = a.ws; const bf16* Z = (const bf16*)(ws + WS_Z); const float* DL = (const float*)(ws + WS_DLAST);
     const int fr = lane & 15, fq = lane >> 4;
@@ -532,46 +553,64 @@
 #pragma unroll
             for (int di = 0; di < 4; ++di) sacc[ci][di] = (f32x4){0.f, 0.f, 0.f, 0.f};
         for (int i = tid; i < 33792 / 16; i += 512) *(LAS v4u*)(lds + R_ST + i * 16) = (v4u){0u, 0u, 0u, 0u};
+        v4u pq[4], pk[4], pt[4], pv; f32x4 po[2] = {(f32x4){0.f, 0.f, 0.f, 0.f}, (f32x4){0.f, 0.f, 0.f, 0.f}};
+#define P3_LOAD(nn) do { const int r0_ = b * SEQ + (nn) * 64; \
+            _Pragma("unroll") for (int i = 0; i < 4; ++i) { const int p = tid + 512 * i, row = p >> 5, pc = p & 31; \
+                pq[i] = *(const v4u*)(Z + (size_t)(r0_ + row) * NZ + cq + pc * 8); pk[i] = *(const v4u*)(Z + (size_t)(r0_ + row) * NZ + ck + pc * 8); } \
+            _Pragma("unroll") for (int i = 0; i < 4; ++i) { const int p = tid + 512 * i, s = p & 63, pc = p >> 6; pt[i] = *(const v4u*)(Z + (size_t)(r0_ + s) * NZ + ck + pc * 8); } \
+            { const int s = tid & 63, pc = tid >> 6; pv = *(const v4u*)(Z + (size_t)(r0_ + s) * NZ + cv + pc * 8); } } while (0)
+        P3_LOAD(0);
         for (int n = 0; n < 32; ++n) {
             const int r0 = b * SEQ + n * 64;
 #pragma unroll
             for (int i = 0; i < 4; ++i) { const int p = tid + 512 * i, row = p >> 5, pc = p & 31;
-                const v4u vq = *(const v4u*)(Z + (size_t)(r0 + row) * NZ + cq + pc * 8), vk = *(const v4u*)(Z + (size_t)(r0 + row) * NZ + ck + pc * 8);
-                *(LAS v4u*)(lds + R_QS + row * QS_STR + pc * 16) = vq; *(LAS v4u*)(lds + R_KS + row * QS_STR + pc * 16) = vk; }
-#pragma unroll
-            for (int i = 0; i < 4; ++i) { const int p = tid + 512 * i, s = p & 63, pc = p >> 6;
-                const v4u vk = *(const v4u*)(Z + (size_t)(r0 + s) * NZ + ck + pc * 8);
+                *(LAS v4u*)(lds + R_QS + row * QS_STR + pc * 16) = pq[i]; *(LAS v4u*)(lds + R_KS + row * QS_STR + pc * 16) = pk[i]; }
+#pragma unroll
+            for (int i = 0; i < 4; ++i) { const int p = tid + 512 * i, s = p & 63, pc = p >> 6; const v4u vk = pt[i];
                 LAS unsigned short* kt = (LAS unsigned short*)(lds + R_KT + (pc * 8) * KT_STR + s * 2);
                 kt[0 * (KT_STR / 2)] = (unsigned short)vk.x; kt[1 * (KT_STR / 2)] = (unsigned short)(vk.x >> 16); kt[2 * (KT_STR / 2)] = (unsigned short)vk.y; kt[3 * (KT_STR / 2)] = (unsigned short)(vk.y >> 16);
                 kt[4 * (KT_STR / 2)] = (unsigned short)vk.z; kt[5 * (KT_STR / 2)] = (unsigned short)(vk.z >> 16); kt[6 * (KT_STR / 2)] = (unsigned short)vk.w; kt[7 * (KT_STR / 2)] = (unsigned short)(vk.w >> 16); }
-            { const int s = tid & 63, pc = tid >> 6;
-                const v4u vv = *(const v4u*)(Z + (size_t)(r0 + s) * NZ + cv + pc * 8);
+            { const int s = tid & 63, pc = tid >> 6; const v4u vv = pv;
                 LAS unsigned short* vt = (LAS unsigned short*)(lds + R_VT + (pc * 8) * KT_STR + s * 2);
                 vt[0 * (KT_STR / 2)] = (unsigned short)vv.x; vt[1 * (KT_STR / 2)] = (unsigned short)(vv.x >> 16); vt[2 * (KT_STR / 2)] = (unsigned short)vv.y; vt[3 * (KT_STR / 2)] = (unsigned short)(vv.y >> 16);
                 vt[4 * (KT_STR / 2)] = (unsigned short)vv.z; vt[5 * (KT_STR / 2)] = (unsigned short)(vv.z >> 16); vt[6 * (KT_STR / 2)] = (unsigned short)vv.w; vt[7 * (KT_STR / 2)] = (unsigned short)(vv.w >> 16); }
             __syncthreads();
-            { const int ti = wave >> 1;
-#pragma unroll
-                for (int sj = 0; sj < 2; ++sj) { const int si = 2 * (wave & 1) + sj; f32x4 acc = (f32x4){0.f, 0.f, 0.f, 0.f};
-#pragma unroll
-                    for (int kk = 0; kk < 8; ++kk) { const bf16x8 af = ldfrag(lds + R_QS + (ti * 16 + fr) * QS_STR + (kk * 32 + fq * 8) * 2), bfm = ldfrag(lds + R_KS + (si * 16 + fr) * QS_STR + (kk * 32 + fq * 8) * 2);
-                        acc = __builtin_amdgcn_mfma_f32_16x16x32_bf16(af, bfm, acc, 0, 0, 0); }
-                    const int s = si * 16 + fr;
-#pragma unroll
-                    for (int e = 0; e < 4; ++e) { const int t = ti * 16 + fq * 4 + e; const float v = (s <= t) ? acc[e] : 0.f;
-                        *(LAS unsigned short*)(lds + R_AS + t * KT_STR + s * 2) = (unsigned short)f2bf(v); } } }
+            {
+                const int rp = (n > 0) ? r0 - 64 : r0;
+#pragma unroll
+                for (int dj = 0; dj < 2; ++dj)
+#pragma unroll
+                    for (int e = 0; e < 4; ++e) O[(size_t)(rp + (wave >> 1) * 16 + fq * 4 + e) * DM + ocol + (2 * (wave & 1) + dj) * 16 + fr] = po[dj][e]; }
+            f32x4 dlv[2];
+#pragma unroll
+            for (int ci = 0; ci < 2; ++ci) { const int c0 = (2 * wave + ci) * 16 + fq * 4;
+                const f32x4 ld = *(const f32x4*)(DL + (size_t)(b * 32 + n) * 1024 + (h & 3) * 256 + c0);
+                dlv[ci] = gla ? ld : (f32x4){dret, dret, dret, dret}; }
+            P3_LOAD(n + 1 < 32 ? n + 1 : 31);
+            const int ti = wave >> 1, hp = wave & 1;
+            f32x4 accA[2], accO[2];
+#pragma unroll
+            for (int j = 0; j < 2; ++j) { accA[j] = (f32x4){0.f, 0.f, 0.f, 0.f}; accO[j] = (f32x4){0.f, 0.f, 0.f, 0.f}; }
+            const bool needA0 = (2 * hp) <= ti, needA1 = (2 * hp + 1) <= ti;
+#define P3_QK_LOOP(NA) do { _Pragma("unroll") for (int kk = 0; kk < 8; ++kk) { const int kb = (kk * 32 + fq * 8) * 2; \
+                const bf16x8 af = ldfrag(lds + R_QS + (ti * 16 + fr) * QS_STR + kb); \
+                const bf16x8 s0 = ldfrag(lds + R_ST + ((2 * hp) * 16 + fr) * QS_STR + kb), s1 = ldfrag(lds + R_ST + ((2 * hp + 1) * 16 + fr) * QS_STR + kb); \
+                accO[0] = __builtin_amdgcn_mfma_f32_16x16x32_bf16(af, s0, accO[0], 0, 0, 0); accO[1] = __builtin_amdgcn_mfma_f32_16x16x32_bf16(af, s1, accO[1], 0, 0, 0); \
+                if (NA >= 1) { const bf16x8 k0f = ldfrag(lds + R_KS + ((2 * hp) * 16 + fr) * QS_STR + kb); accA[0] = __builtin_amdgcn_mfma_f32_16x16x32_bf16(af, k0f, accA[0], 0, 0, 0); } \
+                if (NA >= 2) { const bf16x8 k1f = ldfrag(lds + R_KS + ((2 * hp + 1) * 16 + fr) * QS_STR + kb); accA[1] = __builtin_amdgcn_mfma_f32_16x16x32_bf16(af, k1f, accA[1], 0, 0, 0); } } } while (0)
+            if (needA1) P3_QK_LOOP(2); else if (needA0) P3_QK_LOOP(1); else P3_QK_LOOP(0);
+#pragma unroll
+            for (int sj = 0; sj < 2; ++sj) { const int s = (2 * hp + sj) * 16 + fr;
+#pragma unroll
+                for (int e = 0; e < 4; ++e) { const int t = ti * 16 + fq * 4 + e; const float v = (s <= t) ? accA[sj][e] : 0.f;
+                    *(LAS unsigned short*)(lds + R_AS + t * KT_STR + s * 2) = (unsigned short)f2bf(v); } }
             __syncthreads();
-            { const int ti = wave >> 1;
-#pragma unroll
-                for (int dj = 0; dj < 2; ++dj) { const int di = 2 * (wave & 1) + dj; f32x4 acc = (f32x4){0.f, 0.f, 0.f, 0.f};
-#pragma unroll
-                    for (int kk = 0; kk < 8; ++kk) { const bf16x8 af = ldfrag(lds + R_QS + (ti * 16 + fr) * QS_STR + (kk * 32 + fq * 8) * 2), bfm = ldfrag(lds + R_ST + (di * 16 + fr) * QS_STR + (kk * 32 + fq * 8) * 2);
-                        acc = __builtin_amdgcn_mfma_f32_16x16x32_bf16(af, bfm, acc, 0, 0, 0); }
-#pragma unroll
-                    for (int kk = 0; kk < 2; ++kk) { const bf16x8 af = ldfrag(lds + R_AS + (ti * 16 + fr) * KT_STR + (kk * 32 + fq * 8) * 2), bfm = ldfrag(lds + R_VT + (di * 16 + fr) * KT_STR + (kk * 32 + fq * 8) * 2);
-                        acc = __builtin_amdgcn_mfma_f32_16x16x32_bf16(af, bfm, acc, 0, 0, 0); }
-#pragma unroll
-                    for (int e = 0; e < 4; ++e) O[(size_t)(r0 + ti * 16 + fq * 4 + e) * DM + ocol + di * 16 + fr] = acc[e]; } }
+#pragma unroll
+            for (int kk = 0; kk < 2; ++kk) if (kk * 32 <= ti * 16 + 15) { const int kb = (kk * 32 + fq * 8) * 2;
+                const bf16x8 af = ldfrag(lds + R_AS + (ti * 16 + fr) * KT_STR + kb);
+                const bf16x8 v0 = ldfrag(lds + R_VT + ((2 * hp) * 16 + fr) * KT_STR + kb), v1 = ldfrag(lds + R_VT + ((2 * hp + 1) * 16 + fr) * KT_STR + kb);
+                accO[0] = __builtin_amdgcn_mfma_f32_16x16x32_bf16(af, v0, accO[0], 0, 0, 0); accO[1] = __builtin_amdgcn_mfma_f32_16x16x32_bf16(af, v1, accO[1], 0, 0, 0); }
+            po[0] = accO[0]; po[1] = accO[1];
 #pragma unroll
             for (int ci = 0; ci < 2; ++ci) { const int ct = 2 * wave + ci;
 #pragma unroll
@@ -581,14 +620,178 @@
                         sacc[ci][di] = __builtin_amdgcn_mfma_f32_16x16x32_bf16(af, bfm, sacc[ci][di], 0, 0, 0); } } }
             __syncthreads();
 #pragma unroll
-            for (int ci = 0; ci < 2; ++ci) { const int c0 = (2 * wave + ci) * 16 + fq * 4; f32x4 dl;
-                if (gla) dl = *(const f32x4*)(DL + (size_t)(b * 32 + n) * 1024 + h * 256 + c0); else dl = (f32x4){dret, dret, dret, dret};
+            for (int ci = 0; ci < 2; ++ci) { const int c0 = (2 * wave + ci) * 16 + fq * 4; const f32x4 dl = dlv[ci];
 #pragma unroll
                 for (int di = 0; di < 4; ++di) { sacc[ci][di] = sacc[ci][di] * dl; const f32x4 v = sacc[ci][di];
                     v2u w; w.x = pk2(v[0], v[1]); w.y = pk2(v[2], v[3]);
                     *(LAS v2u*)(lds + R_ST + (di * 16 + fr) * QS_STR + c0 * 2) = w; } }
+        }
+#pragma unroll
+        for (int dj = 0; dj < 2; ++dj)
+#pragma unroll
+            for (int e = 0; e < 4; ++e) O[(size_t)(b * SEQ + 31 * 64 + (wave >> 1) * 16 + fq * 4 + e) * DM + ocol + (2 * (wave & 1) + dj) * 16 + fr] = po[dj][e];
+        __syncthreads();
+#undef P3_LOAD
+#undef P3_QK_LOOP
+        float* SO = a.out + (gla ? OUT_GLA_P : OUT_RET_P) + (size_t)(b * nh + h) * 256 * dv + ds * 64;
+#pragma unroll
+        for (int ci = 0; ci < 2; ++ci)
+#pragma unroll
+            for (int di = 0; di < 4; ++di)
+#pragma unroll
+                for (int e = 0; e < 4; ++e) SO[(size_t)((2 * wave + ci) * 16 + fq * 4 + e) * dv + di * 16 + fr] = sacc[ci][di][e];
+    }
+}
+
+typedef short v4i16_t __attribute__((ext_vector_type(4)));
+__device__ __forceinline__ bf16x8 ld_tr_frag(const LAS unsigned char* tile, int rs, int ks, int ct, int lane) {
+    const int g = lane >> 4, q = (lane >> 2) & 3, p = lane & 3;
+    const LAS unsigned char* a0 = tile + (32 * ks + 8 * g + q) * rs + (16 * ct + 4 * p) * 2;
+    const v4i16_t lo = __builtin_amdgcn_ds_read_tr16_b64_v4i16((LAS v4i16_t*)a0), hi = __builtin_amdgcn_ds_read_tr16_b64_v4i16((LAS v4i16_t*)(a0 + 4 * rs));
+    return (bf16x8){lo.x, lo.y, lo.z, lo.w, hi.x, hi.y, hi.z, hi.w};
+}
+constexpr int VS_STR = 144;
+constexpr int R_DEC = R_END;
+static_assert(R_DEC + 2 * 3072 <= MISC_OFF, "decode vectors fit above the recurrence tiles");
+__device__ __forceinline__ void p3_fused(const Args& a, LAS unsigned char* lds, int vcu, int tid, int wave, int lane) {
+    const int G = 256;
+    const float* ZS = (const float*)(a.ws + WS_ZSLAB); const float* RA = (const float*)(a.ws + WS_RA); const float* CT = (const float*)(a.ws + WS_COS) + 2048 * 128; const float* ST = (const float*)(a.ws + WS_SIN) + 2048 * 128;
+    const float* sgla = a.in[I_SGLA]; const float* sret = a.in[I_SRET];
+    asm volatile("" : "+s"(sgla), "+s"(sret));
+    f32x4 dsv[8]; f32x4 doacc = (f32x4){0.f, 0.f, 0.f, 0.f}, dv4 = (f32x4){0.f, 0.f, 0.f, 0.f};
+    const float* dSin = nullptr; float* dSout = nullptr; float* dSoutPrev = nullptr; float* dOrow = nullptr; float dgam = 0.f; bool dlastPrev = false;
+    unsigned char* ws = a.ws; const bf16* Z = (const bf16*)(ws + WS_Z); const float* DL = (const float*)(ws + WS_DLAST);
+    const int fr = lane & 15, fq = lane >> 4;
+    { const int item = vcu;
+        const bool gla = item < 128; const int it = gla ? item : item - 128;
+        const int b = it >> 5, h = gla ? (it >> 3) & 3 : (it >> 2) & 7, ds = gla ? it & 7 : it & 3;
+        const int dv = gla ? 512 : 256, nh = gla ? 4 : 8;
+        const int cq = (gla ? ZQA : ZQB) + h * 256, ck = (gla ? ZKA : ZKB) + h * 256, cv = (gla ? ZVA : ZVB) + h * dv + ds * 64;
+        float* O = (float*)(ws + (gla ? WS_OA : WS_OB)); const int ocol = h * dv + ds * 64;
+        const float lgam = logf(1.0f - exp2f(-5.0f - (float)h)); const float dret = expf(64.f * lgam);
+        f32x4 sacc[2][4];
+#pragma unroll
+        for (int ci = 0; ci < 2; ++ci)
+#pragma unroll
+            for (int di = 0; di < 4; ++di) sacc[ci][di] = (f32x4){0.f, 0.f, 0.f, 0.f};
+        for (int i = tid; i < 33792 / 16; i += 512) *(LAS v4u*)(lds + R_ST + i * 16) = (v4u){0u, 0u, 0u, 0u};
+        v4u pq[4], pk[4], pv; f32x4 po[2] = {(f32x4){0.f, 0.f, 0.f, 0.f}, (f32x4){0.f, 0.f, 0.f, 0.f}};
+#define P3_LOAD(nn) do { const int r0_ = b * SEQ + (nn) * 64; \
+            _Pragma("unroll") for (int i = 0; i < 4; ++i) { const int p = tid + 512 * i, row = p >> 5, pc = p & 31; \
+                pq[i] = *(const v4u*)(Z + (size_t)(r0_ + row) * NZ + cq + pc * 8); pk[i] = *(const v4u*)(Z + (size_t)(r0_ + row) * NZ + ck + pc * 8); } \
+            { const int s = tid >> 3, pc = tid & 7; pv = *(const v4u*)(Z + (size_t)(r0_ + s) * NZ + cv + pc * 8); } } while (0)
+        P3_LOAD(0);
+        for (int n = 0; n < 32; ++n) {
+            const int r0 = b * SEQ + n * 64;
+#pragma unroll
+            for (int i = 0; i < 4; ++i) { const int p = tid + 512 * i, row = p >> 5, pc = p & 31;
+                *(LAS v4u*)(lds + R_QS + row * QS_STR + pc * 16) = pq[i]; *(LAS v4u*)(lds + R_KS + row * QS_STR + pc * 16) = pk[i]; }
+            { const int s = tid >> 3, pc = tid & 7; *(LAS v4u*)(lds + R_VT + s * VS_STR + pc * 16) = pv; }
             __syncthreads();
+            const int dk = n < 16 ? n >> 3 : 2 + ((n - 16) >> 2), dms = n < 16 ? n & 7 : (n - 16) & 3, dnms = n < 16 ? 8 : 4; const bool dgla = n < 16;
+            const int ddg = dgla ? (tid & 127) : (tid & 63), dcg = dgla ? (tid >> 7) : (tid >> 6), ddv = dgla ? 512 : 256, drpg = dgla ? 64 : 32;
+            LAS float* dbuf = (LAS float*)(lds + R_DEC + (dk & 1) * 3072);
+            if (n > 0) {
+#pragma unroll
+                for (int dj = 0; dj < 2; ++dj)
+#pragma unroll
+                    for (int e = 0; e < 4; ++e) O[(size_t)(r0 - 64 + (wave >> 1) * 16 + fq * 4 + e) * DM + ocol + (2 * (wave & 1) + dj) * 16 + fr] = po[dj][e];
+                const int pdv = n <= 16 ? 512 : 256;
+#pragma unroll
+                for (int u = 0; u < 8; ++u) *(f32x4*)(dSoutPrev + (size_t)u * pdv) = dsv[u];
+                if (dlastPrev) {
+#pragma unroll
+                    for (int e = 0; e < 4; ++e) atomicAdd(dOrow + e, doacc[e]);
+                    doacc = (f32x4){0.f, 0.f, 0.f, 0.f}; }
+            }
+            if (dms == 0) {
+                const int it = dgla ? vcu + 256 * dk : vcu + 256 * (dk - 2);
+                const int db = dgla ? it >> 2 : it >> 3, dh = dgla ? it & 3 : it & 7, drow = MP + db;
+                if (dgla) { const int c = dh * 256 + (tid & 255);
+                    if (tid < 256) { float x = a.in[I_BGLA][c];
+#pragma unroll
+                        for (int j = 0; j < 16; ++j) x += RA[(size_t)drow * 16 + j] * a.in[I_WUP][j * 1024 + c];
+                        dbuf[tid] = expf(log_sigmoid(x) * (1.f / 16.f)); dbuf[256 + tid] = slab_sum(ZS, NZ, db, ZQA + c) * 0.0625f; }
+                    else dbuf[512 + tid - 256] = slab_sum(ZS, NZ, db, ZKA + c); }
+                else if (tid < 256) { const int i = tid & 127, base = (tid < 128 ? ZQB : ZKB) + dh * 256 + i; const float sc = tid < 128 ? 1.0f : 0.0625f;
+                    const float x1 = slab_sum(ZS, NZ, db, base), x2 = slab_sum(ZS, NZ, db, base + 128); const float cs = CT[i], sn = ST[i];
+                    LAS float* dst = dbuf + (tid < 128 ? 256 : 512);
+                    dst[i] = (x1 * cs - x2 * sn) * sc; dst[i + 128] = (x1 * sn + x2 * cs) * sc; }
+                dv4 = slab_sum4(ZS, NZ, db, (dgla ? ZVA + dh * 512 : ZVB + dh * 256) + 4 * ddg);
+                dgam = 1.0f - exp2f(-5.0f - (float)dh);
+                const size_t sbase = (size_t)(db * (dgla ? 4 : 8) + dh) * 256 * ddv + 4 * ddg + (size_t)(dcg * drpg) * ddv;
+                dSin = (dgla ? sgla : sret) + sbase; dSout = a.out + (dgla ? OUT_GLA_S : OUT_RET_S) + sbase;
+                dOrow = (float*)(a.ws + (dgla ? WS_OA : WS_OB)) + (size_t)drow * DM + dh * ddv + 4 * ddg;
+            }
+            f32x4 dlv[2];
+#pragma unroll
+            for (int ci = 0; ci < 2; ++ci) { const int c0 = (2 * wave + ci) * 16 + fq * 4;
+                const f32x4 ld = *(const f32x4*)(DL + (size_t)(b * 32 + n) * 1024 + (h & 3) * 256 + c0);
+                dlv[ci] = gla ? ld : (f32x4){dret, dret, dret, dret}; }
+#pragma unroll
+            for (int u = 0; u < 8; ++u) dsv[u] = *(const f32x4*)(dSin + (size_t)(dms * 8 + u) * ddv);
+            P3_LOAD(n + 1 < 32 ? n + 1 : 31);
+            const int ti = wave >> 1, hp = wave & 1;
+            f32x4 accA[2], accO[2];
+#pragma unroll
+            for (int j = 0; j < 2; ++j) { accA[j] = (f32x4){0.f, 0.f, 0.f, 0.f}; accO[j] = (f32x4){0.f, 0.f, 0.f, 0.f}; }
+            const bool needA0 = (2 * hp) <= ti, needA1 = (2 * hp + 1) <= ti;
+#define P3_QK_LOOP(NA) do { _Pragma("unroll") for (int kk = 0; kk < 8; ++kk) { const int kb = (kk * 32 + fq * 8) * 2; \
+                const bf16x8 af = ldfrag(lds + R_QS + (ti * 16 + fr) * QS_STR + kb); \
+                const bf16x8 s0 = ldfrag(lds + R_ST + ((2 * hp) * 16 + fr) * QS_STR + kb), s1 = ldfrag(lds + R_ST + ((2 * hp + 1) * 16 + fr) * QS_STR + kb); \
+                accO[0] = __builtin_amdgcn_mfma_f32_16x16x32_bf16(af, s0, accO[0], 0, 0, 0); accO[1] = __builtin_amdgcn_mfma_f32_16x16x32_bf16(af, s1, accO[1], 0, 0, 0); \
+                if (NA >= 1) { const bf16x8 k0f = ldfrag(lds + R_KS + ((2 * hp) * 16 + fr) * QS_STR + kb); accA[0] = __builtin_amdgcn_mfma_f32_16x16x32_bf16(af, k0f, accA[0], 0, 0, 0); } \
+                if (NA >= 2) { const bf16x8 k1f = ldfrag(lds + R_KS + ((2 * hp + 1) * 16 + fr) * QS_STR + kb); accA[1] = __builtin_amdgcn_mfma_f32_16x16x32_bf16(af, k1f, accA[1], 0, 0, 0); } } } while (0)
+            if (needA1) P3_QK_LOOP(2); else if (needA0) P3_QK_LOOP(1); else P3_QK_LOOP(0);
+#pragma unroll
+            for (int sj = 0; sj < 2; ++sj) { const int s = (2 * hp + sj) * 16 + fr;
+#pragma unroll
+                for (int e = 0; e < 4; ++e) { const int t = ti * 16 + fq * 4 + e; const float v = (s <= t) ? accA[sj][e] : 0.f;
+                    *(LAS unsigned short*)(lds + R_AS + t * KT_STR + s * 2) = (unsigned short)f2bf(v); } }
+            __syncthreads();
+#pragma unroll
+            for (int kk = 0; kk < 2; ++kk) if (kk * 32 <= ti * 16 + 15) { const int kb = (kk * 32 + fq * 8) * 2;
+                const bf16x8 af = ldfrag(lds + R_AS + (ti * 16 + fr) * KT_STR + kb);
+                const bf16x8 v0 = ld_tr_frag(lds + R_VT, VS_STR, kk, 2 * hp, lane), v1 = ld_tr_frag(lds + R_VT, VS_STR, kk, 2 * hp + 1, lane);
+                accO[0] = __builtin_amdgcn_mfma_f32_16x16x32_bf16(af, v0, accO[0], 0, 0, 0); accO[1] = __builtin_amdgcn_mfma_f32_16x16x32_bf16(af, v1, accO[1], 0, 0, 0); }
+            po[0] = accO[0]; po[1] = accO[1];
+#pragma unroll
+            for (int kk = 0; kk < 2; ++kk) { bf16x8 vf[4];
+#pragma unroll
+                for (int di = 0; di < 4; ++di) vf[di] = ld_tr_frag(lds + R_VT, VS_STR, kk, di, lane);
+#pragma unroll
+                for (int ci = 0; ci < 2; ++ci) { const bf16x8 af = ld_tr_frag(lds + R_KS, QS_STR, kk, 2 * wave + ci, lane);
+#pragma unroll
+                    for (int di = 0; di < 4; ++di) sacc[ci][di] = __builtin_amdgcn_mfma_f32_16x16x32_bf16(af, vf[di], sacc[ci][di], 0, 0, 0); } }
+            __syncthreads();
+#pragma unroll
+            for (int ci = 0; ci < 2; ++ci) { const int c0 = (2 * wave + ci) * 16 + fq * 4; const f32x4 dl = dlv[ci];
+#pragma unroll
+                for (int di = 0; di < 4; ++di) { sacc[ci][di] = sacc[ci][di] * dl; const f32x4 v = sacc[ci][di];
+                    v2u w; w.x = pk2(v[0], v[1]); w.y = pk2(v[2], v[3]);
+                    *(LAS v2u*)(lds + R_ST + (di * 16 + fr) * QS_STR + c0 * 2) = w; } }
+            {
+                const int c0 = dcg * drpg + dms * 8;
+                const f32x4 q0 = *(const LAS f32x4*)(dbuf + 256 + c0), q1 = *(const LAS f32x4*)(dbuf + 256 + c0 + 4), k0 = *(const LAS f32x4*)(dbuf + 512 + c0), k1 = *(const LAS f32x4*)(dbuf + 512 + c0 + 4);
+                f32x4 a0 = (f32x4){dgam, dgam, dgam, dgam}, a1 = a0;
+                if (dgla) { a0 = *(const LAS f32x4*)(dbuf + c0); a1 = *(const LAS f32x4*)(dbuf + c0 + 4); }
+#pragma unroll
+                for (int u = 0; u < 8; ++u) { const float au = u < 4 ? a0[u & 3] : a1[u & 3], ku = u < 4 ? k0[u & 3] : k1[u & 3], qu = u < 4 ? q0[u & 3] : q1[u & 3];
+                    const f32x4 sn = dsv[u] * au + dv4 * ku; dsv[u] = sn; doacc += sn * qu; }
+                dSoutPrev = dSout + (size_t)(dms * 8) * ddv; dlastPrev = (dms == dnms - 1);
+            }
         }
+#pragma unroll
+        for (int dj = 0; dj < 2; ++dj)
+#pragma unroll
+            for (int e = 0; e < 4; ++e) O[(size_t)(b * SEQ + 31 * 64 + (wave >> 1) * 16 + fq * 4 + e) * DM + ocol + (2 * (wave & 1) + dj) * 16 + fr] = po[dj][e];
+#pragma unroll
+        for (int u = 0; u < 8; ++u) *(f32x4*)(dSoutPrev + (size_t)u * 256) = dsv[u];
+#pragma unroll
+        for (int e = 0; e < 4; ++e) atomicAdd(dOrow + e, doacc[e]);
+        __syncthreads();
+#undef P3_LOAD
+#undef P3_QK_LOOP
         float* SO = a.out + (gla ? OUT_GLA_P : OUT_RET_P) + (size_t)(b * nh + h) * 256 * dv + ds * 64;
 #pragma unroll
         for (int ci = 0; ci < 2; ++ci)
@@ -599,14 +802,6 @@
     }
 }
 
-__device__ __forceinline__ float slab_sum(const float* SL, int ld, int b, int col) { float s = 0.f;
-#pragma unroll
-    for (int ks = 0; ks < NSPLIT; ++ks) s += SL[(size_t)(ks * 128 + b) * ld + col];
-    return s; }
-__device__ __forceinline__ f32x4 slab_sum4(const float* SL, int ld, int b, int col) { f32x4 s = (f32x4){0.f, 0.f, 0.f, 0.f};
-#pragma unroll
-    for (int ks = 0; ks < NSPLIT; ++ks) s += *(const f32x4*)(SL + (size_t)(ks * 128 + b) * ld + col);
-    return s; }
 __device__ __forceinline__ void p3_decode(const Args& a, LAS unsigned char* lds, int vcu, int G, int tid) {
     unsigned char* ws = a.ws; const float* ZS = (const float*)(ws + WS_ZSLAB); const float* RA = (const float*)(ws + WS_RA); const float* CT = (const float*)(ws + WS_COS) + 2048 * 128; const float* ST = (const float*)(ws + WS_SIN) + 2048 * 128;
     const float* sgla = a.in[I_SGLA]; const float* sret = a.in[I_SRET];
@@ -745,7 +940,7 @@
     const int lo = args.ph_lo, hi = args.ph_hi;
 #define IN(k) (lo <= (k) && (k) < hi)
 #define SEAM(k) do { if (N_LAUNCHES == 1 && IN(k) && IN((k) + 1)) xcd_barrier(bar); } while (0)
-    if (IN(0)) p0_rows(args, gw, NGW, lane);
+    if (IN(0)) p0_rows(args, lds, gw, NGW, tid, lane);
     SEAM(0);
     if (IN(1)) p1_prep(args, lds, vcu, G, gw, NGW, tid, wave, lane);
     SEAM(1);
@@ -755,7 +950,7 @@
         pg8::gemm_phase<pg8::EpiZ, pg8::SplitOrder, true, true>(lds + RING_OFF, g, S, E);
     }
     SEAM(2);
-    if (IN(3)) { for (int rep = 0; rep < REP3A; ++rep) p3_recurrence(args, lds, vcu, G, tid, wave, lane); for (int rep = 0; rep < REP3B; ++rep) p3_decode(args, lds, vcu, G, tid); }
+    if (IN(3)) { if (G == 256) p3_fused(args, lds, vcu, tid, wave, lane); else { p3_recurrence(args, lds, vcu, G, tid, wave, lane); p3_decode(args, lds, vcu, G, tid); } }
     SEAM(3);
     if (IN(4)) p4_merge(args, lds, vcu, G, gw, NGW, wave, lane);
     SEAM(4);
```

Result: faster. 1.336 ms (-13.7%).
